# Kernel tuning notes

Measured on AMD Instinct MI355X. Metric: run time of the kernel, lower is better.

The kernel has to match this reference:

```python
"""One inference step of a 4-layer hybrid streaming encoder trunk (chunk-causal, CHUNK = 64).

Layer i uses token mixer (i mod 3): 0 = differential attention, 1 = multi-scale retention,
2 = causal chunked spatial-gating MLP. Each layer is a single pre-RMSNorm sub-layer whose
mixer branch carries its own SiLU gate path (Mamba-block style widening); there is no
separate channel mixer.

Inputs:
  x_prompt      (BATCH, SEQ, D_MODEL)          first SEQ frames of BATCH new streams (positions 0..SEQ-1)
  x_sample      (DEC_BATCH, DEC_SEQ, D_MODEL)  next frames of DEC_BATCH running streams (positions PAST_LEN..)
  cache_k_attn  (N_A, DEC_BATCH, PAST_LEN, 2*A_HEADS, A_HD)  post-QK-norm, post-rotary keys of diff-attn layers
  cache_v_attn  (N_A, DEC_BATCH, PAST_LEN, A_HEADS, A_VD)    values of diff-attn layers
  state_ret     (N_B, DEC_BATCH, R_HEADS, R_DK, R_DV)        retention recurrent state
  followed by the weights (see setup_inputs).

Output tuple:
  (y_prompt      (BATCH, SEQ, D_MODEL),
   y_sample      (DEC_BATCH, DEC_SEQ, D_MODEL),
   new_k_attn_prompt (N_A, BATCH, SEQ, 2*A_HEADS, A_HD),
   new_v_attn_prompt (N_A, BATCH, SEQ, A_HEADS, A_VD),
   new_k_attn_sample (N_A, DEC_BATCH, DEC_SEQ, 2*A_HEADS, A_HD),
   new_v_attn_sample (N_A, DEC_BATCH, DEC_SEQ, A_HEADS, A_VD),
   new_state_ret_prompt (N_B, BATCH, R_HEADS, R_DK, R_DV),
   new_state_ret_sample (N_B, DEC_BATCH, R_HEADS, R_DK, R_DV),
   new_v_mix_sample (N_C, DEC_BATCH, DEC_SEQ, M_W))   normalised v rows opening a new 128-chunk
"""
import math
import jax, jax.numpy as jnp
from jax import lax

D_MODEL = 2048
BATCH = 1
SEQ = 16384
DEPTH = 4
DEC_BATCH = 8
DEC_SEQ = 64
PAST_LEN = 2048

CHUNK = 64
N_MIXERS = 3
ROPE_THETA = 10000.0
EPS = 1e-6

A_HD = 64
A_VD = 2 * A_HD
A_HEADS = D_MODEL // A_VD
A_W = A_HEADS * A_VD
Q_BLOCK = 128

R_DK = 256
R_HEADS = D_MODEL // R_DK
R_DV = 2 * R_DK
R_QK = R_HEADS * R_DK
R_V = R_HEADS * R_DV

M_CHUNK = 128
M_GROUPS = 8
M_W = 2 * D_MODEL
M_GD = M_W // M_GROUPS

N_A = (DEPTH + 2) // 3
N_B = (DEPTH + 1) // 3
N_C = DEPTH // 3


def rms_norm(x, w):
    xf = x.astype(jnp.float32)
    y = xf * lax.rsqrt(jnp.mean(xf * xf, axis=-1, keepdims=True) + EPS)
    return (y * w.astype(jnp.float32)).astype(x.dtype)


def rms_norm_plain(x):
    xf = x.astype(jnp.float32)
    return xf * lax.rsqrt(jnp.mean(xf * xf, axis=-1, keepdims=True) + EPS)


def split_heads(x, heads):
    return x.reshape(x.shape[:-1] + (heads, x.shape[-1] // heads))


def rope(x, pos):
    d = x.shape[-1]
    inv = ROPE_THETA ** (-jnp.arange(0, d, 2, dtype=jnp.float32) / d)
    ang = pos.astype(jnp.float32)[:, None] * inv[None, :]
    cos = jnp.cos(ang)[None, :, None, :]
    sin = jnp.sin(ang)[None, :, None, :]
    xf = x.astype(jnp.float32)
    x1, x2 = xf[..., : d // 2], xf[..., d // 2:]
    return jnp.concatenate([x1 * cos - x2 * sin, x2 * cos + x1 * sin], axis=-1).astype(x.dtype)


def diff_lambda(lq1, lk1, lq2, lk2, lam_init):
    f = lambda a: a.astype(jnp.float32)
    return jnp.exp(jnp.sum(f(lq1) * f(lk1))) - jnp.exp(jnp.sum(f(lq2) * f(lk2))) + lam_init


def diff_project(h, pos, w_in, q_gain, k_gain):
    z = h @ w_in
    q, k, v, g = jnp.split(z, 4, axis=-1)
    q = rope(rms_norm(split_heads(q, 2 * A_HEADS), q_gain), pos)
    k = rope(rms_norm(split_heads(k, 2 * A_HEADS), k_gain), pos)
    v = split_heads(v, A_HEADS)
    return q, k, v, g


def diff_attend(q, k, v, q_pos, k_pos, lam):
    b, t = q.shape[:2]
    s_len = k.shape[1]
    sc = jnp.einsum('bthd,bshd->bhts', q.astype(jnp.float32), k.astype(jnp.float32)) * (A_HD ** -0.5)
    visible = k_pos[None, :] < ((q_pos // CHUNK + 1) * CHUNK)[:, None]
    sc = jnp.where(visible[None, None], sc, -jnp.inf)
    p = jax.nn.softmax(sc, axis=-1).reshape(b, A_HEADS, 2, t, s_len)
    a = p[:, :, 0] - lam * p[:, :, 1]
    return jnp.einsum('bhts,bshe->bthe', a, v.astype(jnp.float32))


def diff_output(o, g, sub_gain, lam_init, w_out):
    o = rms_norm(o, sub_gain) * (1.0 - lam_init)
    o = o.reshape(o.shape[:2] + (A_W,)).astype(g.dtype) * jax.nn.silu(g)
    return o @ w_out


def diff_attn_prompt(h, pos, w_in, w_out, q_gain, k_gain, lam, lam_init, sub_gain):
    q, k, v, g = diff_project(h, pos, w_in, q_gain, k_gain)
    b, s = h.shape[:2]
    nb = s // Q_BLOCK
    qb = jnp.moveaxis(q.reshape(b, nb, Q_BLOCK, 2 * A_HEADS, A_HD), 1, 0)
    pb = pos.reshape(nb, Q_BLOCK)
    o = lax.map(lambda blk: diff_attend(blk[0], k, v, blk[1], pos, lam), (qb, pb))
    o = jnp.moveaxis(o, 0, 1).reshape(b, s, A_HEADS, A_VD)
    return diff_output(o, g, sub_gain, lam_init, w_out), k, v


def diff_attn_sample(h, pos, k_past, v_past, w_in, w_out, q_gain, k_gain, lam, lam_init, sub_gain):
    q, k, v, g = diff_project(h, pos, w_in, q_gain, k_gain)
    k_all = jnp.concatenate([k_past.astype(k.dtype), k], axis=1)
    v_all = jnp.concatenate([v_past.astype(v.dtype), v], axis=1)
    k_pos = jnp.arange(k_all.shape[1], dtype=jnp.int32)
    o = diff_attend(q, k_all, v_all, pos, k_pos, lam)
    return diff_output(o, g, sub_gain, lam_init, w_out), k, v


def ret_log_gamma():
    return jnp.log1p(-(2.0 ** (-5.0 - jnp.arange(R_HEADS, dtype=jnp.float32))))


def ret_project(h, pos, w_in):
    z = h @ w_in
    q, k, v, g = jnp.split(z, [R_QK, 2 * R_QK, 2 * R_QK + R_V], axis=-1)
    q = rope(split_heads(q, R_HEADS), pos)
    k = rope(split_heads(k, R_HEADS), pos) * (R_DK ** -0.5)
    v = split_heads(v, R_HEADS)
    return q, k, v, g


def retention_chunk(state, q, k, v):
    L = q.shape[1]
    lg = ret_log_gamma()
    idx = jnp.arange(L, dtype=jnp.float32)
    diff = idx[:, None] - idx[None, :]
    decay = jnp.where(diff >= 0, jnp.exp(lg[:, None, None] * jnp.maximum(diff, 0.0)), 0.0)
    qf, kf, vf = q.astype(jnp.float32), k.astype(jnp.float32), v.astype(jnp.float32)
    inner = jnp.einsum('bihd,bjhd->bhij', qf, kf) * decay[None]
    o = jnp.einsum('bhij,bjhe->bihe', inner, vf)
    cross_decay = jnp.exp(lg[None, :] * (idx[:, None] + 1.0))
    o = o + jnp.einsum('bihd,bhde->bihe', qf, state) * cross_decay[None, :, :, None]
    k_decay = jnp.exp(lg[:, None] * (L - 1.0 - idx[None, :]))
    new_state = state * jnp.exp(lg * L)[None, :, None, None] + jnp.einsum('bjhd,bjhe,hj->bhde', kf, vf, k_decay)
    return new_state, o


def ret_output(o, g, w_out):
    o = rms_norm_plain(o)
    o = o.reshape(o.shape[:2] + (R_V,)).astype(g.dtype) * jax.nn.silu(g)
    return o @ w_out


def retention_prompt(h, pos, w_in, w_out):
    q, k, v, g = ret_project(h, pos, w_in)
    b, s = h.shape[:2]
    nc = s // CHUNK
    to_chunks = lambda a: jnp.moveaxis(a.reshape((b, nc, CHUNK) + a.shape[2:]), 1, 0)
    s0 = jnp.zeros((b, R_HEADS, R_DK, R_DV), jnp.float32)
    s_fin, o = lax.scan(lambda st, xs: retention_chunk(st, xs[0], xs[1], xs[2]), s0,
                        (to_chunks(q), to_chunks(k), to_chunks(v)))
    o = jnp.moveaxis(o, 0, 1).reshape(b, s, R_HEADS, R_DV)
    return ret_output(o, g, w_out), s_fin


def retention_sample(h, pos, state, w_in, w_out):
    q, k, v, g = ret_project(h, pos, w_in)
    s_new, o = retention_chunk(state.astype(jnp.float32), q, k, v)
    return ret_output(o, g, w_out), s_new


def cmlp_branch(h, w_in, w_out, v_gain, w_s, b_s, chunk_len):
    z = h @ w_in
    u, v, g = jnp.split(z, 3, axis=-1)
    v = rms_norm(jax.nn.gelu(v), v_gain)
    b, s = h.shape[:2]
    nc = s // chunk_len
    vc = v.reshape(b, nc, chunk_len, M_GROUPS, M_GD)
    w = jnp.tril(w_s[:, :chunk_len, :chunk_len])
    mix = jnp.einsum('gij,bcjgd->bcigd', w, vc) + b_s[:, :chunk_len].T[None, None, :, :, None]
    y = jax.nn.gelu(u) * mix.reshape(b, s, M_W).astype(u.dtype) * jax.nn.silu(g)
    return y @ w_out, v


def setup_inputs(seed: int = 0) -> dict:
    key = jax.random.key(seed)
    ks = jax.random.split(key, 24)
    nrm = lambda k, shape, scale: jax.random.normal(k, shape, jnp.float32) * scale
    gain = lambda k, shape: 1.0 + 0.01 * jax.random.normal(k, shape, jnp.float32)
    return {
        "x_prompt": nrm(ks[0], (BATCH, SEQ, D_MODEL), 1.0),
        "x_sample": nrm(ks[1], (DEC_BATCH, DEC_SEQ, D_MODEL), 1.0),
        "cache_k_attn": nrm(ks[2], (N_A, DEC_BATCH, PAST_LEN, 2 * A_HEADS, A_HD), 1.0),
        "cache_v_attn": nrm(ks[3], (N_A, DEC_BATCH, PAST_LEN, A_HEADS, A_VD), 1.0),
        "state_ret": nrm(ks[4], (N_B, DEC_BATCH, R_HEADS, R_DK, R_DV), 0.1),
        "norm_w": gain(ks[5], (DEPTH, D_MODEL)),
        "a_w_in": nrm(ks[6], (N_A, D_MODEL, 4 * A_W), D_MODEL ** -0.5),
        "a_w_out": nrm(ks[7], (N_A, A_W, D_MODEL), A_W ** -0.5),
        "a_q_gain": gain(ks[8], (N_A, A_HD)),
        "a_k_gain": gain(ks[9], (N_A, A_HD)),
        "a_lam_q1": nrm(ks[10], (N_A, A_HD), 0.1),
        "a_lam_k1": nrm(ks[11], (N_A, A_HD), 0.1),
        "a_lam_q2": nrm(ks[12], (N_A, A_HD), 0.1),
        "a_lam_k2": nrm(ks[13], (N_A, A_HD), 0.1),
        "a_sub_gain": gain(ks[14], (N_A, A_VD)),
        "r_w_in": nrm(ks[15], (N_B, D_MODEL, 2 * R_QK + 2 * R_V), D_MODEL ** -0.5),
        "r_w_out": nrm(ks[16], (N_B, R_V, D_MODEL), R_V ** -0.5),
        "c_w_in": nrm(ks[17], (N_C, D_MODEL, 3 * M_W), D_MODEL ** -0.5),
        "c_w_out": nrm(ks[18], (N_C, M_W, D_MODEL), M_W ** -0.5),
        "c_v_gain": gain(ks[19], (N_C, M_W)),
        "c_w_s": nrm(ks[20], (N_C, M_GROUPS, M_CHUNK, M_CHUNK), M_CHUNK ** -0.5),
        "c_b_s": 1.0 + nrm(ks[21], (N_C, M_GROUPS, M_CHUNK), 0.1),
    }


def reference(x_prompt, x_sample, cache_k_attn, cache_v_attn, state_ret, norm_w,
              a_w_in, a_w_out, a_q_gain, a_k_gain, a_lam_q1, a_lam_k1, a_lam_q2, a_lam_k2, a_sub_gain,
              r_w_in, r_w_out, c_w_in, c_w_out, c_v_gain, c_w_s, c_b_s):
    hp, hs = x_prompt, x_sample
    s_len = x_prompt.shape[1]
    dec_len = x_sample.shape[1]
    past = cache_k_attn.shape[2]
    pos_p = jnp.arange(s_len, dtype=jnp.int32)
    pos_s = past + jnp.arange(dec_len, dtype=jnp.int32)

    kp_l, vp_l, ks_l, vs_l = [], [], [], []
    sp_l, ss_l, vm_l = [], [], []
    for i in range(DEPTH):
        kind = i % N_MIXERS
        j = i // N_MIXERS
        np_in = rms_norm(hp, norm_w[i])
        ns_in = rms_norm(hs, norm_w[i])
        if kind == 0:
            lam_init = 0.8 - 0.6 * math.exp(-0.3 * i)
            lam = diff_lambda(a_lam_q1[j], a_lam_k1[j], a_lam_q2[j], a_lam_k2[j], lam_init)
            yp, kp, vp = diff_attn_prompt(np_in, pos_p, a_w_in[j], a_w_out[j], a_q_gain[j], a_k_gain[j],
                                          lam, lam_init, a_sub_gain[j])
            ys, kn, vn = diff_attn_sample(ns_in, pos_s, cache_k_attn[j], cache_v_attn[j], a_w_in[j], a_w_out[j],
                                          a_q_gain[j], a_k_gain[j], lam, lam_init, a_sub_gain[j])
            kp_l.append(kp); vp_l.append(vp); ks_l.append(kn); vs_l.append(vn)
        elif kind == 1:
            yp, st_p = retention_prompt(np_in, pos_p, r_w_in[j], r_w_out[j])
            ys, st_s = retention_sample(ns_in, pos_s, state_ret[j], r_w_in[j], r_w_out[j])
            sp_l.append(st_p); ss_l.append(st_s)
        else:
            yp, _ = cmlp_branch(np_in, c_w_in[j], c_w_out[j], c_v_gain[j], c_w_s[j], c_b_s[j], M_CHUNK)
            ys, v_s = cmlp_branch(ns_in, c_w_in[j], c_w_out[j], c_v_gain[j], c_w_s[j], c_b_s[j], dec_len)
            vm_l.append(v_s)
        hp = hp + yp.astype(hp.dtype)
        hs = hs + ys.astype(hs.dtype)

    return (hp, hs, jnp.stack(kp_l), jnp.stack(vp_l), jnp.stack(ks_l), jnp.stack(vs_l),
            jnp.stack(sp_l), jnp.stack(ss_l), jnp.stack(vm_l))
```

## Files before the change

### kernel.hip

```cpp
#include <hip/hip_runtime.h>
#include <cstdio>
#include <cstdint>

__device__ __forceinline__ int lane_now() { int l; asm volatile("v_mbcnt_lo_u32_b32 %0, -1, 0\n\tv_mbcnt_hi_u32_b32 %0, -1, %0" : "=v"(l)); return l; }
namespace pg8 {
#define PG8_LAS __attribute__((address_space(3)))
typedef unsigned short bf16_t;
typedef short bf16x8 __attribute__((ext_vector_type(8)));
typedef float f32x4 __attribute__((ext_vector_type(4)));
typedef unsigned u32x4 __attribute__((ext_vector_type(4)));
constexpr int BM = 256, BK = 64, HALF = 128, HTB = HALF * BK * 2, STAGE_BYTES = 8 * HTB, NXCD = 8, WGM = 8;

__host__ __device__ __forceinline__ int lds_byte(int r, int c) { const int st = (r >> 4) * 2 + (c >> 5), rr = r & 15, cc = c & 31, ob = rr * 64 + cc * 2; return st * 1024 + (ob ^ (((ob >> 9) & 1) << 5)); }
__host__ __device__ __forceinline__ void stage_rc(int b, int& R, int& C) { const int st = b / 1024, sb = b % 1024, swz = sb ^ (((sb >> 9) & 1) << 5); R = (st >> 1) * 16 + swz / 64; C = (st & 1) * 32 + (swz % 64) / 2; }
__host__ __device__ __forceinline__ int perm32(int rho) { const int n = rho >> 4, i = rho & 15; return 8 * (i >> 2) + 4 * n + (i & 3); }

struct Unit { int pm, pn; const char* a; const char* b; };
struct GemmP { int lda, ldb, nt; };

struct StaticOrder {
    int nM, nN, nwg, G, c; const char* A; const char* B; size_t ta, tb;
    __host__ __device__ void init(int nM_, int nN_, int G_, int c_, const void* A_, const void* B_, int lda, int ldb) { nM = nM_; nN = nN_; nwg = nM * nN; G = G_; c = c_; A = (const char*)A_; B = (const char*)B_; ta = (size_t)BM * lda * 2; tb = (size_t)BM * ldb * 2; }
    __host__ __device__ bool next(int i, Unit& u) const {
        const long L = (long)i * G + c; if (L >= nwg) return false;
        int wgid = (int)L; { const int q = nwg / NXCD, r = nwg % NXCD, xcd = wgid % NXCD, off = wgid / NXCD; wgid = (xcd < r ? xcd * (q + 1) : r * (q + 1) + (xcd - r) * q) + off; }
        const int nig = WGM * nN, gid = wgid / nig, fm = gid * WGM, gsz = (nM - fm) < WGM ? (nM - fm) : WGM;
        u.pm = fm + ((wgid % nig) % gsz); u.pn = (wgid % nig) / gsz; u.a = A + (size_t)u.pm * ta; u.b = B + (size_t)u.pn * tb; return true;
    }
    __device__ __forceinline__ void a_ready(const Unit&) const {}
    __device__ __forceinline__ void done(const Unit&) const {}
};

__device__ __forceinline__ unsigned cvt_pk_bf16(float lo, float hi) { unsigned r; asm volatile("v_cvt_pk_bf16_f32 %0, %1, %2" : "=v"(r) : "v"(lo), "v"(hi)); return r; }

struct EpiStoreBf16 {
    static constexpr int BMODE = 1;
    bf16_t* O; int ldc;
    __device__ __forceinline__ void operator()(const f32x4 (&acc)[2][2][4][2], const Unit& u, int wr, int wc, int fr, int fq) const {
        const int row0 = u.pm * BM + wr * 64 + fr; const int col0 = u.pn * BM + wc * 32 + 8 * fq;
#pragma unroll
        for (int ai = 0; ai < 2; ++ai)
#pragma unroll
            for (int m = 0; m < 4; ++m) { bf16_t* rowp = O + (size_t)(row0 + ai * HALF + m * 16) * ldc + col0;
#pragma unroll
                for (int bj = 0; bj < 2; ++bj) { const f32x4 v0 = acc[ai][bj][m][0], v1 = acc[ai][bj][m][1];
                    u32x4 w; w.x = cvt_pk_bf16(v0[0], v0[1]); w.y = cvt_pk_bf16(v0[2], v0[3]); w.z = cvt_pk_bf16(v1[0], v1[1]); w.w = cvt_pk_bf16(v1[2], v1[3]);
                    *(u32x4*)(rowp + bj * HALF) = w; } }
    }
};
struct EpiResid {
    static constexpr int BMODE = 0;
    const float* base_p; const float* base_s; float* out; int split;
    __device__ __forceinline__ void operator()(const f32x4 (&acc)[2][2][4][2], const Unit& u, int wr, int wc, int fr, int fq) const {
        const int col0 = u.pn * BM + wc * 32 + 4 * fq;
#pragma unroll
        for (int ai = 0; ai < 2; ++ai)
#pragma unroll
            for (int m = 0; m < 4; ++m) { const int r = u.pm * BM + ai * HALF + wr * 64 + m * 16 + fr;
                const float* bp = (r < split) ? base_p + (size_t)r * 2048 : base_s + (size_t)(r - split) * 2048; float* op = out + (size_t)r * 2048;
#pragma unroll
                for (int bj = 0; bj < 2; ++bj)
#pragma unroll
                    for (int n = 0; n < 2; ++n) { const int c = col0 + bj * HALF + n * 16; const f32x4 bs = *(const f32x4*)(bp + c); *(f32x4*)(op + c) = bs + acc[ai][bj][m][n]; }
                if (m & 1) asm volatile("" ::: "memory"); }
    }
};

template <class Epi, class Sched, bool ALIGN_EPI = true>
__device__ __forceinline__ void gemm_phase(PG8_LAS unsigned char* lds, const GemmP g, const Sched& S, const Epi& E, int tid) {
    asm volatile("" : "+v"(tid));
    const int wid = __builtin_amdgcn_readfirstlane(tid >> 6), lane = tid & 63, wr = wid >> 2, wc = wid & 3, fr = lane & 15, fq = lane >> 4;
    const int nt = g.nt;
    unsigned voffA[2], voffB[2];
#pragma unroll
    for (int i = 0; i < 2; ++i) { int R, C; stage_rc(tid * 16 + i * 8192, R, C); const int Rb = Epi::BMODE == 2 ? (64 * (R >> 5) + perm32(R & 31)) : Epi::BMODE == 1 ? ((R & ~31) + perm32(R & 31)) : R;
        voffA[i] = (unsigned)(R * g.lda + C) * 2u; voffB[i] = (unsigned)(Rb * g.ldb + C) * 2u; }
    const size_t kstep = (size_t)(BK * 2);
    const size_t hstepA = (size_t)HALF * g.lda * 2, hstepB = (size_t)(Epi::BMODE == 2 ? 32 : HALF) * g.ldb * 2;
    const unsigned ldsw = (unsigned)wid * 1024u;
    const int aoff = lds_byte(wr * 64 + fr, fq * 8), boff = lds_byte(wc * 32 + fr, fq * 8);
#define PG8_SA(b, h) (((b) * 2 + (h)) * HTB)
#define PG8_SB(b, h) ((4 + (b) * 2 + (h)) * HTB)
#define PG8_STAGE(bufoff, gbase, voff) do { _Pragma("unroll") for (int _i = 0; _i < 2; ++_i) \
        __builtin_amdgcn_global_load_lds((const unsigned*)((const char*)(gbase) + (voff)[_i]), (PG8_LAS unsigned*)(lds + (bufoff) + ldsw + _i * 8192), 16, 0, 0); } while (0)
#define PG8_LDA(dst, b, h) do { _Pragma("unroll") for (int m = 0; m < 4; ++m) _Pragma("unroll") for (int k = 0; k < 2; ++k) dst[m][k] = *(const PG8_LAS bf16x8*)(lds + PG8_SA(b, h) + aoff + m * 2048 + k * 1024); } while (0)
#define PG8_LDB(dst, b, h) do { _Pragma("unroll") for (int n = 0; n < 2; ++n) _Pragma("unroll") for (int k = 0; k < 2; ++k) dst[n][k] = *(const PG8_LAS bf16x8*)(lds + PG8_SB(b, h) + boff + n * 2048 + k * 1024); } while (0)
#define PG8_MMA(ai, bj, At, Bt) do { __builtin_amdgcn_s_setprio(1); _Pragma("unroll") for (int m = 0; m < 4; ++m) _Pragma("unroll") for (int n = 0; n < 2; ++n) _Pragma("unroll") for (int k = 0; k < 2; ++k) \
        acc[ai][bj][m][n] = __builtin_amdgcn_mfma_f32_16x16x32_bf16(Bt[n][k], At[m][k], acc[ai][bj][m][n], 0, 0, 0); __builtin_amdgcn_s_setprio(0); } while (0)
#define PG8_WAIT_V(n) asm volatile("s_waitcnt vmcnt(" #n ")" ::: "memory")
#define PG8_WAIT_L(n) asm volatile("s_waitcnt lgkmcnt(" #n ")" ::: "memory")
#define PG8_BAR __builtin_amdgcn_s_barrier()
#define PG8_SCHED __builtin_amdgcn_sched_barrier(0)
    Unit cur, nxt; int ui = 0;
    if (!S.next(0, cur)) return;
    f32x4 acc[2][2][4][2];
#pragma unroll
    for (int a = 0; a < 2; ++a)
#pragma unroll
        for (int b = 0; b < 2; ++b)
#pragma unroll
            for (int m = 0; m < 4; ++m)
#pragma unroll
                for (int n = 0; n < 2; ++n) acc[a][b][m][n] = (f32x4){0.f, 0.f, 0.f, 0.f};
    bf16x8 At[4][2], B0[2][2], B1[2][2];
    const char* cA = cur.a; const char* cB = cur.b;
    S.a_ready(cur);
    PG8_STAGE(PG8_SB(0, 0), cB, voffB); PG8_STAGE(PG8_SB(0, 1), cB + hstepB, voffB); PG8_STAGE(PG8_SA(0, 0), cA, voffA); PG8_STAGE(PG8_SA(0, 1), cA + hstepA, voffA);
    if (wr == 1) PG8_BAR;
    PG8_WAIT_V(2); PG8_BAR;
    PG8_STAGE(PG8_SB(1, 0), cB + kstep, voffB); PG8_STAGE(PG8_SA(1, 0), cA + kstep, voffA); PG8_STAGE(PG8_SB(1, 1), cB + hstepB + kstep, voffB);
    PG8_WAIT_V(6); PG8_BAR;
    for (;;) {
        const bool has_next = S.next(ui + 1, nxt);
        const char* nA = has_next ? nxt.a : cA; const char* nB = has_next ? nxt.b : cB;
        for (int t = 0; t < nt; t += 2) {
            const bool last = (t == nt - 2);
            const char* a1 = cA + (size_t)(t + 1) * kstep;
            const char* a2 = last ? nA : cA + (size_t)(t + 2) * kstep; const char* b2 = last ? nB : cB + (size_t)(t + 2) * kstep;
            const char* a3 = a2 + kstep; const char* b3 = b2 + kstep;
            if (last && has_next) S.a_ready(nxt);
            PG8_LDB(B0, 0, 0); PG8_LDB(B1, 0, 1); PG8_SCHED; PG8_LDA(At, 0, 0); PG8_STAGE(PG8_SA(1, 1), a1 + hstepA, voffA);
            PG8_WAIT_V(8); PG8_WAIT_L(0); PG8_BAR; PG8_MMA(0, 0, At, B0); PG8_MMA(0, 1, At, B1); PG8_BAR; PG8_SCHED;
            PG8_LDA(At, 0, 1); PG8_STAGE(PG8_SB(0, 0), b2, voffB); PG8_STAGE(PG8_SB(0, 1), b2 + hstepB, voffB); PG8_STAGE(PG8_SA(0, 0), a2, voffA);
            PG8_WAIT_V(8); PG8_WAIT_L(0); PG8_BAR; PG8_MMA(1, 0, At, B0); PG8_MMA(1, 1, At, B1); PG8_BAR; PG8_SCHED;
            PG8_LDB(B0, 1, 0); PG8_LDB(B1, 1, 1); PG8_SCHED; PG8_LDA(At, 1, 0); PG8_STAGE(PG8_SA(0, 1), a2 + hstepA, voffA);
            PG8_WAIT_V(8); PG8_WAIT_L(0); PG8_BAR; PG8_MMA(0, 0, At, B0); PG8_MMA(0, 1, At, B1); PG8_BAR; PG8_SCHED;
            PG8_LDA(At, 1, 1); PG8_STAGE(PG8_SB(1, 0), b3, voffB); PG8_STAGE(PG8_SB(1, 1), b3 + hstepB, voffB); PG8_STAGE(PG8_SA(1, 0), a3, voffA);
            PG8_WAIT_V(8); PG8_WAIT_L(0); PG8_BAR; PG8_MMA(1, 0, At, B0); PG8_MMA(1, 1, At, B1); PG8_BAR; PG8_SCHED;
        }
        if constexpr (ALIGN_EPI) { if (wr == 0) PG8_BAR; }
        E(acc, cur, wr, wc, fr, fq); S.done(cur);
        if (!has_next) break;
#pragma unroll
        for (int a = 0; a < 2; ++a)
#pragma unroll
            for (int b = 0; b < 2; ++b)
#pragma unroll
                for (int m = 0; m < 4; ++m)
#pragma unroll
                    for (int n = 0; n < 2; ++n) acc[a][b][m][n] = (f32x4){0.f, 0.f, 0.f, 0.f};
        cur = nxt; cA = nA; cB = nB; ++ui;
        if constexpr (ALIGN_EPI) { if (wr == 1) PG8_BAR; }
    }
    PG8_WAIT_V(0);
    if constexpr (!ALIGN_EPI) { if (wr == 0) PG8_BAR; }
    PG8_BAR;
#undef PG8_SA
#undef PG8_SB
#undef PG8_STAGE
#undef PG8_LDA
#undef PG8_LDB
#undef PG8_MMA
#undef PG8_WAIT_V
#undef PG8_WAIT_L
#undef PG8_BAR
#undef PG8_SCHED
}
}

constexpr int NWAVES = 8, NTHR = 512;
constexpr int DM = 2048, MP = 16384, MS = 512, MT = MP + MS, PAST = 2048, DECL = 64, NB = 8;
constexpr int KCROWS = PAST + DECL;
constexpr float EPS = 1e-6f;
constexpr float LOG2E = 1.4426950408889634f;
constexpr float C2 = 0.125f * LOG2E;

enum { I_XP = 0, I_XS, I_CK, I_CV, I_SR, I_NW, I_AWIN, I_AWOUT, I_AQG, I_AKG, I_LQ1, I_LK1, I_LQ2, I_LK2, I_ASG, I_RWIN, I_RWOUT, I_CWIN, I_CWOUT, I_CVG, I_CWS, I_CBS, N_IN };
constexpr size_t O_YP = 0, O_YS = O_YP + (size_t)MP * DM, O_KP = O_YS + (size_t)MS * DM, O_VP = O_KP + 2 * (size_t)MP * DM, O_KS = O_VP + 2 * (size_t)MP * DM, O_VS = O_KS + 2 * (size_t)MS * DM,
                 O_SP = O_VS + 2 * (size_t)MS * DM, O_SS = O_SP + (size_t)8 * 256 * 512, O_VM = O_SS + (size_t)NB * 8 * 256 * 512, O_END = O_VM + (size_t)MS * 4096;

constexpr size_t MiB = 1u << 20;
constexpr size_t WS_CTL = 0, CTL_ZERO_BYTES = 1 * MiB;
constexpr size_t WS_WAIN0 = 8 * MiB, WS_WAOUT0 = 40 * MiB, WS_WRIN = 48 * MiB, WS_WROUT = 96 * MiB, WS_WCIN = 112 * MiB, WS_WCOUT = 160 * MiB, WS_WAIN1 = 176 * MiB, WS_WAOUT1 = 208 * MiB;
constexpr size_t WS_XN = 216 * MiB, WS_Z = 282 * MiB;
constexpr size_t WS_QS = 546 * MiB, WS_KP = 612 * MiB, WS_VP = 676 * MiB, WS_KC = 740 * MiB, WS_VC = 806 * MiB, WS_AOA = 872 * MiB;
constexpr size_t WS_KT = 112 * MiB, WS_RG = 282 * MiB, WS_QP = 414 * MiB, WS_KN = 546 * MiB, WS_VS = 612 * MiB, WS_ORET = 900 * MiB;
constexpr size_t WS_GU = 282 * MiB, WS_SG = 414 * MiB, WS_GVT = 546 * MiB, WS_WM = 678 * MiB, WS_SSQ = 744 * MiB, WS_GVS = 752 * MiB;
constexpr size_t WS_GA = 282 * MiB;
constexpr size_t WS_KVX = 184 * MiB;
constexpr size_t WS_TABR = 1040 * MiB, WS_TABA = 1056 * MiB, WS_END = 1060 * MiB;

#define GAS __attribute__((address_space(1)))
#define LAS __attribute__((address_space(3)))
typedef unsigned short bf16;
typedef unsigned v4u __attribute__((ext_vector_type(4)));
typedef unsigned v2u __attribute__((ext_vector_type(2)));
typedef float f32x4 __attribute__((ext_vector_type(4)));
typedef GAS unsigned gu32;
#define RLX_AGENT __ATOMIC_RELAXED, __HIP_MEMORY_SCOPE_AGENT
#define LDS_WAIT() asm volatile("s_waitcnt lgkmcnt(0)" ::: "memory")
#define VM_WAIT() asm volatile("s_waitcnt vmcnt(0)" ::: "memory")
__device__ __forceinline__ unsigned f2bf(float f) { unsigned u = __builtin_bit_cast(unsigned, f); return (u + 0x7fffu + ((u >> 16) & 1u)) >> 16; }
__device__ __forceinline__ unsigned pk2(float lo, float hi) { return f2bf(lo) | (f2bf(hi) << 16); }
__device__ __forceinline__ float bf2f(unsigned short b) { return __builtin_bit_cast(float, (unsigned)b << 16); }
__device__ __forceinline__ float bflo(unsigned w) { return __builtin_bit_cast(float, w << 16); }
__device__ __forceinline__ float bfhi(unsigned w) { return __builtin_bit_cast(float, w & 0xffff0000u); }
__device__ __forceinline__ float silu_f(float x) { return x / (1.f + __expf(-x)); }
__device__ __forceinline__ float gelu_tanh_f(float x) { const float u = 0.7978845608028654f * (x + 0.044715f * x * x * x); return x / (1.f + __expf(-2.f * u)); }
__device__ __forceinline__ float wave_sum(float v) {
#pragma unroll
    for (int o = 1; o < 64; o <<= 1) v += __shfl_xor(v, o);
    return v;
}
__device__ __forceinline__ void rope_cs(int pos, int i, int nf, float& c, float& s) {
    const float inv = exp2f(-(float)i / (float)nf * 13.287712379549449f);
    const double a = (double)pos * (double)inv * 0.15915494309189535;
    const float r = (float)(a - floor(a));
    c = __builtin_amdgcn_cosf(r); s = __builtin_amdgcn_sinf(r);
}

#define XB_TMO      128
#define XB_XCNT(j)  (256  + 64 * (j))
#define XB_XSUB(j)  (1280 + 64 * (j))
#define XB_XGEN(j)  (2304 + 64 * (j))
#define XB_TOP      3328
#define XB_TOPGEN   3392
#define XCD_BAR_WORDS 3456
#define XB_SPIN_CAP (1u << 22)
__device__ __forceinline__ unsigned xb_ld(unsigned* p)              { return __hip_atomic_load(p, __ATOMIC_RELAXED, __HIP_MEMORY_SCOPE_AGENT); }
__device__ __forceinline__ unsigned xb_add(unsigned* p, unsigned v) { return __hip_atomic_fetch_add(p, v, __ATOMIC_RELAXED, __HIP_MEMORY_SCOPE_AGENT); }
__device__ __forceinline__ unsigned xb_xcc_id() { return (unsigned)__builtin_amdgcn_s_getreg((3 << 11) | 20) & 0xFu; }
#define XB_SPIN(cond, bar) do { unsigned _sp = 0; while (cond) { __builtin_amdgcn_s_sleep(1); \
    if ((++_sp & 255u) == 0u) { if (xb_ld(&(bar)[XB_TMO])) break; if (_sp > XB_SPIN_CAP) { atomicAdd(&(bar)[XB_TMO], 1u); break; } } } } while (0)
struct XcdBarrier { unsigned* bar; unsigned x; volatile LAS unsigned* st; };
__device__ __forceinline__ XcdBarrier xcd_barrier_post(unsigned* bar, volatile LAS unsigned* st) {
    XcdBarrier b; b.bar = bar; b.x = xb_xcc_id(); b.st = st;
    if (threadIdx.x == 0) (void)xb_add(&bar[XB_XCNT(b.x)], 1u);
    return b;
}
__device__ __forceinline__ void xcd_barrier_complete(unsigned* bar, unsigned x, unsigned& nloc, unsigned& nx) {
    const unsigned G = gridDim.x * gridDim.y * gridDim.z;
    unsigned sum, cnt, mine, sp = 0u;
    for (;;) {
        sum = 0u; cnt = 0u; mine = 0u;
#pragma unroll
        for (unsigned j = 0; j < 16; ++j) { const unsigned c = xb_ld(&bar[XB_XCNT(j)]); sum += c; cnt += (c > 0u) ? 1u : 0u; mine = (j == x) ? c : mine; }
        if (sum == G) break;
        __builtin_amdgcn_s_sleep(1);
        if ((++sp & 255u) == 0u) { if (xb_ld(&bar[XB_TMO])) break; if (sp > XB_SPIN_CAP) { atomicAdd(&bar[XB_TMO], 1u); break; } }
    }
    nloc = mine > 0u ? mine : 1u; nx = cnt > 0u ? cnt : 1u;
}
__device__ __forceinline__ void xcd_barrier(const XcdBarrier& b, bool leader) {
    asm volatile("s_waitcnt vmcnt(0)" ::: "memory");
    __syncthreads();
    if (leader) {
        unsigned* bar = b.bar;
        __builtin_amdgcn_s_waitcnt(0);
        unsigned nloc = b.st[0], nx = b.st[1];
        if (nloc == 0u) { xcd_barrier_complete(bar, b.x, nloc, nx); b.st[0] = nloc; b.st[1] = nx; }
        const unsigned old = xb_add(&bar[XB_XSUB(b.x)], 1u);
        const unsigned gen = old / nloc;
        if (old + 1u == (gen + 1u) * nloc) {
            __builtin_amdgcn_fence(__ATOMIC_RELEASE, "agent");
            asm volatile("s_waitcnt vmcnt(0)" ::: "memory");
            const unsigned og = xb_add(&bar[XB_TOP], 1u);
            const unsigned tg = og / nx;
            if (og + 1u == (tg + 1u) * nx) xb_add(&bar[XB_TOPGEN], 1u);
            else XB_SPIN(xb_ld(&bar[XB_TOPGEN]) == tg, bar);
            __builtin_amdgcn_fence(__ATOMIC_ACQUIRE, "agent");
            xb_add(&bar[XB_XGEN(b.x)], 1u);
            asm volatile("s_waitcnt vmcnt(0)" ::: "memory");
        } else {
            XB_SPIN(xb_ld(&bar[XB_XGEN(b.x)]) == gen, bar);
            __builtin_amdgcn_fence(__ATOMIC_ACQUIRE, "agent");
            asm volatile("s_waitcnt vmcnt(0)" ::: "memory");
        }
    }
    __syncthreads();
}

constexpr int RING_OFF = 0, RING_BYTES = 139264;
constexpr int MISC_OFF = RING_BYTES;
constexpr int LDS_BYTES = 147456;
struct Args { const float* in[N_IN]; float* out; unsigned char* ws; int ph_lo, ph_hi; };
struct Frame {
    LAS unsigned char* lds; int tid, lane, wave, G, bid;
    const float* const* in; float* out; unsigned char* ws;
};

__device__ __forceinline__ void p0_transpose_item(const float* W, int K, int N, bf16* WT, LAS float* scr, int item, int lane) {
    const int nblk = N / 32, kb = item / nblk, nb = item % nblk, k0 = 64 * kb, n0 = 32 * nb;
#pragma unroll 8
    for (int i = 0; i < 32; ++i) { const int kk = 2 * i + (lane >> 5); scr[kk * 33 + (lane & 31)] = W[(size_t)(k0 + kk) * N + n0 + (lane & 31)]; }
    LDS_WAIT(); asm volatile("" ::: "memory");
    const int c = lane & 7;
#pragma unroll
    for (int j = 0; j < 4; ++j) { const int n = (lane >> 3) + 8 * j; const LAS float* s = scr + (8 * c) * 33 + n;
        v4u o; o.x = pk2(s[0 * 33], s[1 * 33]); o.y = pk2(s[2 * 33], s[3 * 33]); o.z = pk2(s[4 * 33], s[5 * 33]); o.w = pk2(s[6 * 33], s[7 * 33]);
        *(GAS v4u*)(WT + (size_t)(n0 + n) * K + k0 + 8 * c) = o; }
    LDS_WAIT(); asm volatile("" ::: "memory");
}
__device__ __forceinline__ void transpose_weight(Frame& F, const float* W, int K, int N, bf16* WT) {
    LAS float* scr = (LAS float*)(F.lds + RING_OFF + F.wave * 16384);
    const int gw = F.bid * NWAVES + F.wave, NGW = F.G * NWAVES, nitems = (K / 64) * (N / 32);
    for (int it = gw; it < nitems; it += NGW) p0_transpose_item(W, K, N, WT, scr, it, F.lane);
}
__device__ __forceinline__ void norm_rows(Frame& F, const float* src_p, const float* src_s, const float* w, bf16* XN) {
    const int gw = F.bid * NWAVES + F.wave, NGW = F.G * NWAVES;
    for (int m = gw; m < MT; m += NGW) {
        const float* xrow = (m < MP) ? src_p + (size_t)m * DM : src_s + (size_t)(m - MP) * DM;
        const GAS f32x4* xr = (const GAS f32x4*)xrow + F.lane; const GAS f32x4* wr = (const GAS f32x4*)w + F.lane;
        f32x4 v[8]; float s = 0.f;
#pragma unroll
        for (int j = 0; j < 8; ++j) { v[j] = xr[64 * j]; s += (v[j].x * v[j].x + v[j].y * v[j].y) + (v[j].z * v[j].z + v[j].w * v[j].w); }
        const float rstd = 1.f / sqrtf(wave_sum(s) * (1.f / DM) + EPS);
        GAS v2u* o8 = (GAS v2u*)(XN + (size_t)m * DM) + F.lane;
#pragma unroll
        for (int j = 0; j < 8; ++j) { const f32x4 g = wr[64 * j]; v2u o; o.x = pk2(v[j].x * rstd * g.x, v[j].y * rstd * g.y); o.y = pk2(v[j].z * rstd * g.z, v[j].w * rstd * g.w); o8[64 * j] = o; }
    }
}
__device__ __forceinline__ void cache_cvt(Frame& F, const float* ck, const float* cv, bf16* KC, bf16* VC) {
    const size_t nvec = (size_t)NB * PAST * DM / 4;
    const size_t gt = (size_t)F.bid * NTHR + F.tid, NG = (size_t)F.G * NTHR;
    for (size_t i = gt; i < 2 * nvec; i += NG) {
        const bool isv = i >= nvec; const size_t e = (isv ? i - nvec : i) * 4;
        const size_t brow = e / DM, col = e % DM, b = brow / PAST, t = brow % PAST;
        const f32x4 x = *(const GAS f32x4*)((isv ? cv : ck) + e);
        v2u o; o.x = pk2(x.x, x.y); o.y = pk2(x.z, x.w);
        *(GAS v2u*)((isv ? VC : KC) + ((b * KCROWS + t) * DM + col)) = o;
    }
}
__device__ __forceinline__ int tw_chunks(int K, int N) { return (K / 64) * (N / 32) / 64; }
__device__ __forceinline__ void tw_run(Frame& F, const float* W, int K, int N, bf16* WT, int c) {
    LAS float* scr = (LAS float*)(F.lds + RING_OFF + F.wave * 16384);
#pragma unroll 1
    for (int i = 0; i < 8; ++i) p0_transpose_item(W, K, N, WT, scr, c * 64 + F.wave * 8 + i, F.lane);
}
constexpr int CC_CHUNKS = 2 * (NB * PAST * DM / 4) / 8192;
__device__ __forceinline__ void cc_run(Frame& F, const float* ck, const float* cv, bf16* KC, bf16* VC, int c) {
    const size_t nvec = (size_t)NB * PAST * DM / 4;
#pragma unroll 4
    for (int k = 0; k < 16; ++k) { const size_t i = (size_t)c * 8192 + k * NTHR + F.tid;
        const bool isv = i >= nvec; const size_t e = (isv ? i - nvec : i) * 4; const size_t brow = e / DM, col = e % DM, b = brow / PAST, t = brow % PAST;
        const f32x4 x = *(const GAS f32x4*)((isv ? cv : ck) + e); v2u o; o.x = pk2(x.x, x.y); o.y = pk2(x.z, x.w);
        *(GAS v2u*)((isv ? VC : KC) + ((b * KCROWS + t) * DM + col)) = o; }
}
constexpr int TR_CHUNKS = MP * 128 / 8192;
__device__ __forceinline__ void tr_run(Frame& F, float* tab, int c) {
#pragma unroll 1
    for (int k = 0; k < 16; ++k) { const size_t e = (size_t)c * 8192 + k * NTHR + F.tid; float cs, sn; rope_cs((int)(e >> 7), (int)(e & 127), 128, cs, sn); tab[2 * e] = cs; tab[2 * e + 1] = sn; }
}
__device__ __forceinline__ int row_pos(int row) { return row < MP ? row : PAST + ((row - MP) & 63); }

struct EpiAIn {
    static constexpr int BMODE = 2;
    pg8::bf16_t *Qs, *KP, *VP, *KC, *VC, *GA; float *okp, *ovp, *oks, *ovs; const float* tab; const float* qg; const float* kg;
    __device__ __forceinline__ void operator()(const pg8::f32x4 (&acc)[2][2][4][2], const pg8::Unit& u, int wr, int wc, int fr, int fq) const {
        { const int l_ = lane_now(); fr = l_ & 15; fq = l_ >> 4; }
        const int pn = u.pn, pm = u.pm, typ = pn >> 3, cl = ((pn & 7) * 4 + wc) * 64 + 8 * fq;
        float g1[8], g2[8];
        if (typ < 2) { const float* gp = (typ == 0 ? qg : kg) + 8 * fq; const pg8::f32x4 a = *(const pg8::f32x4*)gp, b = *(const pg8::f32x4*)(gp + 4), c = *(const pg8::f32x4*)(gp + 32), d = *(const pg8::f32x4*)(gp + 36);
#pragma unroll
            for (int e = 0; e < 4; ++e) { g1[e] = a[e]; g1[4 + e] = b[e]; g2[e] = c[e]; g2[4 + e] = d[e]; } }
#pragma unroll
        for (int ai = 0; ai < 2; ++ai)
#pragma unroll
            for (int m = 0; m < 4; ++m) {
                const int i = ai * 128 + wr * 64 + m * 16 + fr; const size_t row = (size_t)pm * 256 + i;
                float x1[8], x2[8];
#pragma unroll
                for (int e = 0; e < 4; ++e) { x1[e] = acc[ai][0][m][0][e]; x1[4 + e] = acc[ai][0][m][1][e]; x2[e] = acc[ai][1][m][0][e]; x2[4 + e] = acc[ai][1][m][1][e]; }
                size_t drow; pg8::bf16_t* dk; pg8::bf16_t* dv; float* fk; float* fv;
                if (pm < 64) { drow = row; dk = KP; dv = VP; fk = okp + row * DM; fv = ovp + row * DM; }
                else { const int s_ = (int)(row - MP); drow = (size_t)(s_ >> 6) * KCROWS + PAST + (s_ & 63); dk = KC; dv = VC; fk = oks + (size_t)s_ * DM; fv = ovs + (size_t)s_ * DM; }
                if (typ < 2) {
                    float ss = 0.f;
#pragma unroll
                    for (int k = 0; k < 8; ++k) ss += x1[k] * x1[k] + x2[k] * x2[k];
                    ss += __shfl_xor(ss, 16); ss += __shfl_xor(ss, 32);
                    const float rstd = 1.f / sqrtf(ss * (1.f / 64.f) + EPS);
                    const int pos = pm < 64 ? (int)row : PAST + (i & 63);
                    const float* tp = tab + ((size_t)pos * 32 + 8 * fq) * 2; float o1[8], o2[8];
#pragma unroll
                    for (int q4 = 0; q4 < 4; ++q4) { const pg8::f32x4 t = *(const pg8::f32x4*)(tp + 4 * q4);
#pragma unroll
                        for (int z = 0; z < 2; ++z) { const int k = 2 * q4 + z; const float c = t[2 * z], s = t[2 * z + 1], y1 = x1[k] * rstd * g1[k], y2 = x2[k] * rstd * g2[k]; o1[k] = y1 * c - y2 * s; o2[k] = y2 * c + y1 * s; } }
                    if (typ == 0) { v4u w1, w2;
                        w1.x = pk2(o1[0] * C2, o1[1] * C2); w1.y = pk2(o1[2] * C2, o1[3] * C2); w1.z = pk2(o1[4] * C2, o1[5] * C2); w1.w = pk2(o1[6] * C2, o1[7] * C2);
                        w2.x = pk2(o2[0] * C2, o2[1] * C2); w2.y = pk2(o2[2] * C2, o2[3] * C2); w2.z = pk2(o2[4] * C2, o2[5] * C2); w2.w = pk2(o2[6] * C2, o2[7] * C2);
                        *(v4u*)(Qs + row * DM + cl) = w1; *(v4u*)(Qs + row * DM + cl + 32) = w2;
                    } else { v4u w1, w2;
                        w1.x = pk2(o1[0], o1[1]); w1.y = pk2(o1[2], o1[3]); w1.z = pk2(o1[4], o1[5]); w1.w = pk2(o1[6], o1[7]);
                        w2.x = pk2(o2[0], o2[1]); w2.y = pk2(o2[2], o2[3]); w2.z = pk2(o2[4], o2[5]); w2.w = pk2(o2[6], o2[7]);
                        *(v4u*)(dk + drow * DM + cl) = w1; *(v4u*)(dk + drow * DM + cl + 32) = w2;
                        *(pg8::f32x4*)(fk + cl) = (pg8::f32x4){o1[0], o1[1], o1[2], o1[3]}; *(pg8::f32x4*)(fk + cl + 4) = (pg8::f32x4){o1[4], o1[5], o1[6], o1[7]};
                        *(pg8::f32x4*)(fk + cl + 32) = (pg8::f32x4){o2[0], o2[1], o2[2], o2[3]}; *(pg8::f32x4*)(fk + cl + 36) = (pg8::f32x4){o2[4], o2[5], o2[6], o2[7]}; }
                } else { v4u w1, w2;
                    w1.x = pk2(x1[0], x1[1]); w1.y = pk2(x1[2], x1[3]); w1.z = pk2(x1[4], x1[5]); w1.w = pk2(x1[6], x1[7]);
                    w2.x = pk2(x2[0], x2[1]); w2.y = pk2(x2[2], x2[3]); w2.z = pk2(x2[4], x2[5]); w2.w = pk2(x2[6], x2[7]);
                    if (typ == 2) { *(v4u*)(dv + drow * DM + cl) = w1; *(v4u*)(dv + drow * DM + cl + 32) = w2;
                        *(pg8::f32x4*)(fv + cl) = (pg8::f32x4){x1[0], x1[1], x1[2], x1[3]}; *(pg8::f32x4*)(fv + cl + 4) = (pg8::f32x4){x1[4], x1[5], x1[6], x1[7]};
                        *(pg8::f32x4*)(fv + cl + 32) = (pg8::f32x4){x2[0], x2[1], x2[2], x2[3]}; *(pg8::f32x4*)(fv + cl + 36) = (pg8::f32x4){x2[4], x2[5], x2[6], x2[7]}; }
                    else { *(v4u*)(GA + row * DM + cl) = w1; *(v4u*)(GA + row * DM + cl + 32) = w2; }
                }
                if (m & 1) asm volatile("" ::: "memory");
            }
    }
};
__device__ __forceinline__ void attn_table(Frame& F, float* tab) {
    const size_t gt = (size_t)F.bid * NTHR + F.tid, NG = (size_t)F.G * NTHR;
    for (size_t e = gt; e < (size_t)MP * 32; e += NG) { float c, s; rope_cs((int)(e >> 5), (int)(e & 31), 32, c, s); tab[2 * e] = c; tab[2 * e + 1] = s; }
}
namespace dattn {
typedef short bf16x8 __attribute__((ext_vector_type(8)));
typedef short s16x4 __attribute__((ext_vector_type(4)));
typedef short v4i16_t __attribute__((ext_vector_type(4)));
typedef float f32x16 __attribute__((ext_vector_type(16)));
typedef unsigned u32x4 __attribute__((ext_vector_type(4)));
typedef __attribute__((address_space(3))) const char* lds_cptr;
constexpr int RINGB = 98304, WSF_OFF = RINGB, XCHB = 18432, STP = 144;
__device__ __forceinline__ int crow(int r, int hi) { return (r & 3) + 8 * (r >> 2) + 4 * hi; }
__device__ __forceinline__ void glds16(const void* gsrc, unsigned lds_dst) { unsigned keep;
    asm volatile("s_mov_b32 %0, m0\n\ts_mov_b32 m0, %2\n\ts_nop 0\n\tglobal_load_lds_dwordx4 %1, off\n\ts_mov_b32 m0, %0" : "=&s"(keep) : "v"(gsrc), "s"(lds_dst) : "memory"); }
typedef float f32x2_t __attribute__((ext_vector_type(2))); typedef __bf16 bf16x2_t __attribute__((ext_vector_type(2)));
__device__ __forceinline__ unsigned cvtpk_s(float lo, float hi) { f32x2_t v = {lo, hi}; bf16x2_t b = __builtin_convertvector(v, bf16x2_t); return __builtin_bit_cast(unsigned, b); }
#define DA_WAIT_BAR(N) asm volatile("s_waitcnt vmcnt(" #N ") lgkmcnt(0)\n\ts_barrier" ::: "memory")
__device__ __forceinline__ s16x4 vtr(lds_cptr p) { return __builtin_bit_cast(s16x4, __builtin_amdgcn_ds_read_tr16_b64_v4i16((__attribute__((address_space(3))) v4i16_t*)p)); }
struct Unit { const bf16* Q; const bf16* K; const bf16* V; const bf16* G; bf16* AO; int NT; int full; int dma0; };

constexpr int KSLOT = 16384, VSLOT = 16384, VRING = 3 * KSLOT;
#define DA_SBAR() __builtin_amdgcn_sched_barrier(0)
#define DA_PIN(x) asm volatile("" : "+v"(x))
#define DA_MFMA(a, b, c) __builtin_amdgcn_mfma_f32_32x32x16_bf16(a, b, c, 0, 0, 0)
template <bool QK, bool PV, int VAR>
__device__ __forceinline__ void step(lds_cptr kpn, lds_cptr vp, const bf16x8 (&qr)[4], bf16x8 (&kf)[8], f32x16 (&o)[4], u32x4 (&pw)[4], float& l_reg) {
    f32x16 C0 = f32x16{}, C1 = f32x16{};
    s16x4 vlo[4], vhi[4];
#define DA_FOFF(f) ((((f) & 3) * 4096) + (((f) >> 2) * 1024))
#pragma unroll
    for (int a = 0; a < 8; ++a) {
        if constexpr (PV) { if (a >= 4) { if (VAR != 4) { vlo[a - 4] = vtr(vp + DA_FOFF(a - 4)); vhi[a - 4] = vtr(vp + DA_FOFF(a - 4) + 512); } else { vlo[a - 4] = s16x4{1, 2, 3, 4}; vhi[a - 4] = s16x4{5, 6, 7, 8}; } DA_SBAR(); } }
        if constexpr (QK) {
            if (a & 1) C1 = (a < 2) ? DA_MFMA(kf[a], qr[a >> 1], f32x16{}) : DA_MFMA(kf[a], qr[a >> 1], C1);
            else       C0 = (a < 2) ? DA_MFMA(kf[a], qr[a >> 1], f32x16{}) : DA_MFMA(kf[a], qr[a >> 1], C0);
            DA_SBAR();
        }
    }
    u32x4 pwn[4]; pwn[0] = u32x4{}; pwn[1] = u32x4{}; pwn[2] = u32x4{}; pwn[3] = u32x4{};
    float s0 = 0.f, s1 = 0.f;
#pragma unroll
    for (int p = 0; p < 16; ++p) {
        if constexpr (PV) {
            const bf16x8 vf = (bf16x8){vlo[p & 3][0], vlo[p & 3][1], vlo[p & 3][2], vlo[p & 3][3], vhi[p & 3][0], vhi[p & 3][1], vhi[p & 3][2], vhi[p & 3][3]};
            if (VAR != 3) o[p & 3] = DA_MFMA(__builtin_bit_cast(bf16x8, pw[p >> 2]), vf, o[p & 3]); else { o[p & 3][0] += __builtin_bit_cast(float, (int)vf[0] | ((int)vf[4] << 16)); }
            if (p < 12 && VAR != 4) { vlo[p & 3] = vtr(vp + DA_FOFF(p + 4)); vhi[p & 3] = vtr(vp + DA_FOFF(p + 4) + 512); }
        }
        if constexpr (QK) {
            float e0, e1;
            if (VAR == 2) { if (p < 8) { e0 = C0[2 * p]; e1 = C0[2 * p + 1]; } else { e0 = C1[2 * p - 16]; e1 = C1[2 * p - 15]; } }
            else if (p < 8) { e0 = __builtin_amdgcn_exp2f(C0[2 * p]); e1 = __builtin_amdgcn_exp2f(C0[2 * p + 1]); }
            else       { e0 = __builtin_amdgcn_exp2f(C1[2 * p - 16]); e1 = __builtin_amdgcn_exp2f(C1[2 * p - 15]); }
            s0 += e0; s1 += e1; pwn[p >> 2][p & 3] = cvtpk_s(e0, e1);
            DA_PIN(s0); DA_PIN(s1); DA_PIN(pwn[p >> 2]);
            if (p >= 8 && VAR != 6) { const int j = p - 8; kf[j] = *(const __attribute__((address_space(3))) bf16x8*)(kpn + (j >> 1) * 2048 + (j & 1) * 512); }
        }
        DA_SBAR();
    }
    if constexpr (QK) { l_reg += s0 + s1; pw[0] = pwn[0]; pw[1] = pwn[1]; pw[2] = pwn[2]; pw[3] = pwn[3]; }
#undef DA_FOFF
}

template <int VAR>
__device__ __forceinline__ void attn_unit(const Unit& u, char* shm, float lam, float one_m_li, const float* sub_gain, int tid) {
    asm volatile("" : "+v"(tid));
    const int lane = tid & 63, r32 = lane & 31, hi = lane >> 5; const int wid = __builtin_amdgcn_readfirstlane(tid >> 6), s = wid >> 2, g = wid & 3;
    const int NT = u.NT; const int wt = u.full ? (g < 2 ? NT - 1 : NT) : (g < 2 ? NT : 0);
    const unsigned lds0 = (unsigned)(uintptr_t)shm;
    float* wsf = (float*)(shm + WSF_OFF) + wid * 64;
    const bf16* ksrc = u.K + (long)lane * DM + wid * 8;
    const bf16* vsrc = u.V + (long)(16 * (wid & 3) + (lane >> 2)) * DM + (wid >> 2) * 32 + (lane & 3) * 8;
    const unsigned kdst = lds0 + wid * 1024, vdst = lds0 + VRING + wid * 1024;
#define DA_DMA_K(t, slot) do { const int tt_ = u.dma0 ? 0 : (t) < NT ? (t) : NT - 1; const bf16* kp_ = ksrc + (long)tt_ * 64 * DM; \
        glds16(kp_, (unsigned)__builtin_amdgcn_readfirstlane(kdst + (slot) * KSLOT)); glds16(kp_ + 64, (unsigned)__builtin_amdgcn_readfirstlane(kdst + 8192 + (slot) * KSLOT)); } while (0)
#define DA_DMA_V(t, slot) do { const int tt_ = u.dma0 ? 0 : (t) < NT ? (t) : NT - 1; const bf16* vp_ = vsrc + (long)tt_ * 64 * DM; \
        glds16(vp_, (unsigned)__builtin_amdgcn_readfirstlane(vdst + (slot) * VSLOT)); glds16(vp_ + 64, (unsigned)__builtin_amdgcn_readfirstlane(vdst + 8192 + (slot) * VSLOT)); } while (0)
    const lds_cptr shm3 = (lds_cptr)shm;
    const lds_cptr kp0 = shm3 + s * 8192 + hi * 1024 + r32 * 16;
    const lds_cptr vp0 = shm3 + VRING + ((lane >> 4) & 1) * 32 + (lane & 3) * 8 + (4 * hi + ((lane & 15) >> 2)) * 64;
    DA_DMA_K(0, 0); DA_DMA_K(1, 1); DA_DMA_K(2, 2); DA_DMA_V(0, 0);
    bf16x8 qr[4];
    { const bf16* Qw = u.Q + (long)(32 * g + r32) * DM + s * 64;
#pragma unroll
      for (int d0 = 0; d0 < 4; ++d0) qr[d0] = (wt > 0) ? *reinterpret_cast<const bf16x8*>(Qw + d0 * 16 + hi * 8) : (bf16x8){0, 0, 0, 0, 0, 0, 0, 0}; }
    asm volatile("" : "+v"(qr[0]), "+v"(qr[1]), "+v"(qr[2]), "+v"(qr[3]));
    f32x16 o[4]; o[0] = f32x16{}; o[1] = f32x16{}; o[2] = f32x16{}; o[3] = f32x16{};
    float l_reg = 0.f;
    u32x4 pw[4]; pw[0] = u32x4{}; pw[1] = u32x4{}; pw[2] = u32x4{}; pw[3] = u32x4{};
    DA_WAIT_BAR(0);
    bf16x8 kf[8];
#pragma unroll
    for (int j = 0; j < 8; ++j) kf[j] = *(const __attribute__((address_space(3))) bf16x8*)(kp0 + (j >> 1) * 2048 + (j & 1) * 512);
    int ks_cur = 0  , vs_prev = 2  ;
#define DA_TOP(t) \
        DA_WAIT_BAR(4);                                          \
        const int ks_next = (ks_cur == 2) ? 0 : ks_cur + 1, vs_cur = (vs_prev == 2) ? 0 : vs_prev + 1, vs_next = (vs_cur == 2) ? 0 : vs_cur + 1; \
        if (VAR != 7) { DA_DMA_K((t) + 3, ks_cur); DA_DMA_V((t) + 1, vs_next); }       \
        const lds_cptr kpn = kp0 + ks_next * KSLOT; const lds_cptr vp = vp0 + vs_prev * VSLOT; (void)kpn; (void)vp
#define DA_ROT() do { ks_cur = ks_next; vs_prev = vs_cur; } while (0)
    int t = 0;
    { DA_TOP(0); if (wt > 0) step<true, false, VAR>(kpn, vp, qr, kf, o, pw, l_reg); DA_ROT(); t = 1; }
    for (; t < wt; ++t) { DA_TOP(t); step<true, true, VAR>(kpn, vp, qr, kf, o, pw, l_reg); DA_ROT(); }
    if (wt > 0) { DA_TOP(t); step<false, true, VAR>(kpn, vp, qr, kf, o, pw, l_reg); DA_ROT(); ++t; }
    for (; t <= NT; ++t) { DA_TOP(t); DA_ROT(); }
#undef DA_TOP
#undef DA_ROT
    { auto rr = __builtin_amdgcn_permlane32_swap(__float_as_uint(l_reg), __float_as_uint(l_reg), false, false); l_reg = __uint_as_float(rr[0]) + __uint_as_float(rr[1]); }
    if (hi == 0) wsf[r32] = l_reg;
    DA_WAIT_BAR(0);
    float rli[16];
#pragma unroll
    for (int r = 0; r < 16; ++r) { const float lq = wsf[crow(r, hi)]; rli[r] = (s == 0 ? 1.f : -lam) / lq; }
    int le = lane; asm volatile("" : "+v"(le));
    const int r32e = le & 31, hie = le >> 5;
    float* xch = (float*)(shm + g * XCHB);
    if (s == 1 && wt > 0) {
#pragma unroll
        for (int db = 0; db < 4; ++db)
#pragma unroll
            for (int r = 0; r < 16; ++r) xch[(db * 16 + r) * 64 + le] = o[db][r] * rli[r];
    }
    DA_WAIT_BAR(0);
    if (s == 0 && wt > 0) {
#pragma unroll
        for (int db = 0; db < 4; ++db)
#pragma unroll
            for (int r = 0; r < 16; ++r) o[db][r] = o[db][r] * rli[r] + xch[(db * 16 + r) * 64 + le];
        asm volatile("s_waitcnt lgkmcnt(0)" ::: "memory");
#pragma unroll
        for (int db = 0; db < 4; ++db)
#pragma unroll
            for (int r = 0; r < 16; ++r) xch[crow(r, hie) * STP + 32 * db + r32e] = o[db][r];
        asm volatile("s_waitcnt lgkmcnt(0)" ::: "memory");
        const int row = le >> 1, half = le & 1;
        float v[64]; float ss = 0.f;
#pragma unroll
        for (int k = 0; k < 16; ++k) { const f32x4 x = *(const f32x4*)(xch + row * STP + half * 64 + 4 * k); v[4 * k] = x.x; v[4 * k + 1] = x.y; v[4 * k + 2] = x.z; v[4 * k + 3] = x.w; ss += (x.x * x.x + x.y * x.y) + (x.z * x.z + x.w * x.w); }
        ss += __shfl_xor(ss, 1);
        const float sc = one_m_li / sqrtf(ss * (1.f / 128.f) + EPS);
        const bf16* gp = u.G + (long)(32 * g + row) * DM + half * 64; bf16* op = u.AO + (long)(32 * g + row) * DM + half * 64; const float* sg = sub_gain + half * 64;
#pragma unroll
        for (int k = 0; k < 8; ++k) { const v4u g4 = *(const v4u*)(gp + 8 * k); const f32x4 ga = *(const f32x4*)(sg + 8 * k), gb = *(const f32x4*)(sg + 8 * k + 4);
            const float gg[8] = {bflo(g4.x), bfhi(g4.x), bflo(g4.y), bfhi(g4.y), bflo(g4.z), bfhi(g4.z), bflo(g4.w), bfhi(g4.w)};
            const float gn[8] = {ga.x, ga.y, ga.z, ga.w, gb.x, gb.y, gb.z, gb.w}; float y[8];
#pragma unroll
            for (int e = 0; e < 8; ++e) y[e] = v[8 * k + e] * sc * gn[e] * silu_f(gg[e]);
            v4u w; w.x = pk2(y[0], y[1]); w.y = pk2(y[2], y[3]); w.z = pk2(y[4], y[5]); w.w = pk2(y[6], y[7]);
            *(v4u*)(op + 8 * k) = w; }
    }
    DA_WAIT_BAR(0);
#undef DA_DMA_K
#undef DA_DMA_V
}
}
template <int VAR = 0>
__device__ __forceinline__ void attn_fast(Frame& F, const bf16* Qs, const bf16* KP, const bf16* VP, const bf16* KC, const bf16* VC, const bf16* GA  , bf16* AO,
                                          float lam, float one_m_li, const float* sub_gain, int dma0 = 0) {
    const int NU = 2048 + 16 * NB;
    const bool xcd = (F.G == 256);
    for (int i = 0;; ++i) {
        int qb, h, b = -1;
        if (xcd) { const int x = F.bid & 7, r = F.bid >> 3;
            if (i < 8) { h = x + 8 * (i >> 2); qb = 127 - ((i & 3) * 32 + ((i & 1) ? 31 - r : r)); }
            else if (i == 8 && r < 16) { h = x + 8 * (r >> 3); b = r & 7; qb = 0; }
            else break;
        } else { const int idx = i * F.G + ((i & 1) ? F.G - 1 - F.bid : F.bid); if (idx >= NU) break;
            if (idx < 2048) { qb = 127 - (idx >> 4); h = idx & 15; } else { const int j = idx - 2048; b = j >> 4; h = j & 15; qb = 0; } }
        dattn::Unit u; u.dma0 = dma0;
        if (b < 0) { const long row0 = 128L * qb;
            u.Q = Qs + row0 * DM + h * 128; u.K = KP + h * 128; u.V = VP + h * 128; u.G = GA + row0 * DM + h * 128; u.AO = AO + row0 * DM + h * 128; u.NT = 2 * qb + 2; u.full = 1; }
        else { const long row0 = MP + 64L * b;
            u.Q = Qs + row0 * DM + h * 128; u.K = KC + (long)b * KCROWS * DM + h * 128; u.V = VC + (long)b * KCROWS * DM + h * 128; u.G = GA + row0 * DM + h * 128; u.AO = AO + row0 * DM + h * 128; u.NT = KCROWS / 64; u.full = 0; }
        dattn::attn_unit<VAR>(u, (char*)F.lds + RING_OFF, lam, one_m_li, sub_gain, F.tid);
    }
}
constexpr int RBLK = 72;
__device__ __forceinline__ float ret_lg2(int h) { return log2f(1.f - exp2f(-5.f - (float)h)); }
struct EpiRet {
    static constexpr int BMODE = 0;
    pg8::bf16_t* QP; pg8::bf16_t* KN; pg8::bf16_t* KT; pg8::bf16_t* VS; pg8::bf16_t* RG; const float* tab;
    __device__ __forceinline__ void operator()(const pg8::f32x4 (&acc)[2][2][4][2], const pg8::Unit& u, int wr, int wc, int fr, int fq) const {
        { const int l_ = lane_now(); fr = l_ & 15; fq = l_ >> 4; }
        const int pn = u.pn, pm = u.pm;
#pragma unroll
        for (int ai = 0; ai < 2; ++ai)
#pragma unroll
            for (int m = 0; m < 4; ++m) {
                const int i = ai * 128 + wr * 64 + m * 16 + fr; const size_t row = (size_t)pm * 256 + i;
                const int J = pm < 64 ? pm : 64 + 4 * (pm - 64) + (i >> 6), jj = pm < 64 ? i : (i & 63), pos = pm < 64 ? (int)row : PAST + (i & 63);
                if (pn < 16) {
                    const int h = pn & 7; const bool isk = pn >= 8; const float sc = isk ? 0.0625f : 1.f;
#pragma unroll
                    for (int n = 0; n < 2; ++n) { const int c1 = wc * 32 + n * 16 + 4 * fq;
                        const pg8::f32x4 t0 = *(const pg8::f32x4*)(tab + ((size_t)pos * 128 + c1) * 2), t1 = *(const pg8::f32x4*)(tab + ((size_t)pos * 128 + c1) * 2 + 4);
                        const pg8::f32x4 x1 = acc[ai][0][m][n], x2 = acc[ai][1][m][n];
                        const float cs[4] = {t0[0], t0[2], t1[0], t1[2]}, sn[4] = {t0[1], t0[3], t1[1], t1[3]}; float o1[4], o2[4];
#pragma unroll
                        for (int e = 0; e < 4; ++e) { o1[e] = (x1[e] * cs[e] - x2[e] * sn[e]) * sc; o2[e] = (x2[e] * cs[e] + x1[e] * sn[e]) * sc; }
                        v2u w1, w2; w1.x = pk2(o1[0], o1[1]); w1.y = pk2(o1[2], o1[3]); w2.x = pk2(o2[0], o2[1]); w2.y = pk2(o2[2], o2[3]);
                        if (!isk) { pg8::bf16_t* p = QP + row * 4096 + h * 512 + 256 + c1; *(v2u*)p = w1; *(v2u*)(p + 128) = w2; }
                        else { pg8::bf16_t* p = KN + row * 2048 + h * 256 + c1; *(v2u*)p = w1; *(v2u*)(p + 128) = w2;
                            pg8::bf16_t* t = KT + ((size_t)(J * 8 + h) * 256 + c1) * 256 + jj;
#pragma unroll
                            for (int e = 0; e < 4; ++e) { t[(size_t)e * 256] = (pg8::bf16_t)f2bf(o1[e]); t[(size_t)(128 + e) * 256] = (pg8::bf16_t)f2bf(o2[e]); } } }
                } else if (pn < 32) {
                    const int h = (pn - 16) >> 1, half = (pn - 16) & 1; const float f = exp2f(-(float)(1 + jj) * ret_lg2(h));
#pragma unroll
                    for (int bj = 0; bj < 2; ++bj)
#pragma unroll
                        for (int n = 0; n < 2; ++n) { const int dv = half * 256 + bj * 128 + wc * 32 + n * 16 + 4 * fq; pg8::bf16_t* t = VS + ((size_t)(J * 8 + h) * 512 + dv) * 512 + jj;
#pragma unroll
                            for (int e = 0; e < 4; ++e) t[(size_t)e * 512] = (pg8::bf16_t)f2bf(acc[ai][bj][m][n][e] * f); }
                } else {
#pragma unroll
                    for (int bj = 0; bj < 2; ++bj)
#pragma unroll
                        for (int n = 0; n < 2; ++n) { const int c = (pn - 32) * 256 + bj * 128 + wc * 32 + n * 16 + 4 * fq; const pg8::f32x4 x = acc[ai][bj][m][n];
                            v2u w; w.x = pk2(x[0], x[1]); w.y = pk2(x[2], x[3]); *(v2u*)(RG + row * 4096 + c) = w; }
                }
            }
    }
};
__device__ __forceinline__ size_t ret_row0(int J) { return J < 64 ? (size_t)256 * J : (size_t)MP + 64 * (J - 64); }
struct RetQKOrder {
    int G, c; const char* QP; const char* KN;
    __device__ __forceinline__ bool next(int i, pg8::Unit& u) const { const int L = i * G + c; if (L >= RBLK * 8) return false; const int J = L >> 3, h = L & 7; const size_t r0 = ret_row0(J);
        u.pm = J; u.pn = h; u.a = QP + (r0 * 4096 + h * 512 + 256) * 2; u.b = KN + (r0 * 2048 + h * 256) * 2; return true; }
    __device__ __forceinline__ void a_ready(const pg8::Unit&) const {}
    __device__ __forceinline__ void done(const pg8::Unit&) const {}
};
struct EpiRetQK {
    static constexpr int BMODE = 1;
    pg8::bf16_t* QP;
    __device__ __forceinline__ void operator()(const pg8::f32x4 (&acc)[2][2][4][2], const pg8::Unit& u, int wr, int wc, int fr, int fq) const {
        { const int l_ = lane_now(); fr = l_ & 15; fq = l_ >> 4; }
        const int J = u.pm, h = u.pn, nv = J < 64 ? 256 : 64; const size_t r0 = ret_row0(J);
#pragma unroll
        for (int ai = 0; ai < 2; ++ai)
#pragma unroll
            for (int m = 0; m < 4; ++m) { const int i = ai * 128 + wr * 64 + m * 16 + fr;
                if (i < nv) {
#pragma unroll
                    for (int bj = 0; bj < 2; ++bj) { const int j0 = bj * 128 + wc * 32 + 8 * fq; const pg8::f32x4 v0 = acc[ai][bj][m][0], v1 = acc[ai][bj][m][1]; float x[8] = {v0[0], v0[1], v0[2], v0[3], v1[0], v1[1], v1[2], v1[3]};
#pragma unroll
                        for (int k = 0; k < 8; ++k) x[k] = (j0 + k <= i) ? x[k] : 0.f;
                        v4u w; w.x = pk2(x[0], x[1]); w.y = pk2(x[2], x[3]); w.z = pk2(x[4], x[5]); w.w = pk2(x[6], x[7]);
                        *(v4u*)(QP + (r0 + i) * 4096 + h * 512 + j0) = w; } } }
    }
};
struct RetOOrder {
    int G, c; const char* QP; const char* VS;
    __device__ __forceinline__ bool next(int i, pg8::Unit& u) const { const int L = i * G + c; if (L >= RBLK * 16) return false; const int J = L >> 4, r = L & 15, h = r >> 1, half = r & 1; const size_t r0 = ret_row0(J);
        u.pm = J; u.pn = r; u.a = QP + (r0 * 4096 + h * 512) * 2; u.b = VS + (((size_t)(J * 8 + h) * 512 + half * 256) * 512) * 2; return true; }
    __device__ __forceinline__ void a_ready(const pg8::Unit&) const {}
    __device__ __forceinline__ void done(const pg8::Unit&) const {}
};
struct EpiRetO {
    static constexpr int BMODE = 1;
    pg8::bf16_t* O;
    __device__ __forceinline__ void operator()(const pg8::f32x4 (&acc)[2][2][4][2], const pg8::Unit& u, int wr, int wc, int fr, int fq) const {
        { const int l_ = lane_now(); fr = l_ & 15; fq = l_ >> 4; }
        const int J = u.pm, h = u.pn >> 1, half = u.pn & 1, nv = J < 64 ? 256 : 64; const size_t r0 = ret_row0(J); const float lg = ret_lg2(h);
#pragma unroll
        for (int ai = 0; ai < 2; ++ai)
#pragma unroll
            for (int m = 0; m < 4; ++m) { const int i = ai * 128 + wr * 64 + m * 16 + fr;
                if (i < nv) { const float f = exp2f((float)(i + 1) * lg);
#pragma unroll
                    for (int bj = 0; bj < 2; ++bj) { const int j0 = bj * 128 + wc * 32 + 8 * fq; const pg8::f32x4 v0 = acc[ai][bj][m][0] * f, v1 = acc[ai][bj][m][1] * f;
                        v4u w; w.x = pk2(v0[0], v0[1]); w.y = pk2(v0[2], v0[3]); w.z = pk2(v1[0], v1[1]); w.w = pk2(v1[2], v1[3]);
                        *(v4u*)(O + (r0 + i) * 4096 + h * 512 + half * 256 + j0) = w; } } }
    }
};
struct RetKVOrder {
    int G, c; const char* VS; const char* KT;
    __device__ __forceinline__ bool next(int i, pg8::Unit& u) const { const int L = i * G + c; if (L >= RBLK * 16) return false; const int J = L >> 4, r = L & 15, h = r >> 1, half = r & 1;
        u.pm = J; u.pn = r; u.a = VS + (((size_t)(J * 8 + h) * 512 + half * 256) * 512) * 2; u.b = KT + ((size_t)(J * 8 + h) * 256 * 256) * 2; return true; }
    __device__ __forceinline__ void a_ready(const pg8::Unit&) const {}
    __device__ __forceinline__ void done(const pg8::Unit&) const {}
};
struct EpiRetKV {
    static constexpr int BMODE = 1;
    pg8::bf16_t* VS; pg8::bf16_t* KVX;
    __device__ __forceinline__ void operator()(const pg8::f32x4 (&acc)[2][2][4][2], const pg8::Unit& u, int wr, int wc, int fr, int fq) const {
        { const int l_ = lane_now(); fr = l_ & 15; fq = l_ >> 4; }
        const int J = u.pm, h = u.pn >> 1, half = u.pn & 1;
        pg8::bf16_t* base; int pitch;
        if (J < 63) { base = VS + ((size_t)((J + 1) * 8 + h) * 512 + half * 256) * 512 + 256; pitch = 512; }
        else { base = KVX + ((size_t)((J - 63) * 8 + h) * 512 + half * 256) * 256; pitch = 256; }
#pragma unroll
        for (int ai = 0; ai < 2; ++ai)
#pragma unroll
            for (int m = 0; m < 4; ++m) { pg8::bf16_t* rowp = base + (size_t)(ai * 128 + wr * 64 + m * 16 + fr) * pitch + wc * 32 + 8 * fq;
#pragma unroll
                for (int bj = 0; bj < 2; ++bj) { const pg8::f32x4 v0 = acc[ai][bj][m][0], v1 = acc[ai][bj][m][1];
                    v4u w; w.x = pk2(v0[0], v0[1]); w.y = pk2(v0[2], v0[3]); w.z = pk2(v1[0], v1[1]); w.w = pk2(v1[2], v1[3]);
                    *(v4u*)(rowp + bj * 128) = w; } }
    }
};
__device__ __forceinline__ void ret_scan(Frame& F, bf16* VS, const bf16* KVX, const float* state_in, float* osp, float* oss) {
    const int gt = F.bid * NTHR + F.tid;
    for (int c = gt; c < 8 * 512 * 32; c += F.G * NTHR) {
        const int h = c >> 14, dv = (c >> 5) & 511, dk0 = (c & 31) * 8; const float lg = ret_lg2(h), g256 = exp2f(256.f * lg), g64 = exp2f(64.f * lg);
        float S[8];
#pragma unroll
        for (int k = 0; k < 8; ++k) S[k] = 0.f;
        bf16* slot = VS + ((size_t)h * 512 + dv) * 512 + 256 + dk0;
        *(v4u*)slot = (v4u){0u, 0u, 0u, 0u};
        v4u nx = *(const v4u*)(slot + (size_t)8 * 512 * 512);
        for (int J = 1; J < 64; ++J) {
            const v4u kv = nx; bf16* sj = slot + (size_t)J * 8 * 512 * 512;
            if (J < 63) nx = *(const v4u*)(sj + (size_t)8 * 512 * 512);
            const float x[8] = {bflo(kv.x), bfhi(kv.x), bflo(kv.y), bfhi(kv.y), bflo(kv.z), bfhi(kv.z), bflo(kv.w), bfhi(kv.w)};
#pragma unroll
            for (int k = 0; k < 8; ++k) S[k] = (S[k] + x[k]) * g256;
            v4u w; w.x = pk2(S[0], S[1]); w.y = pk2(S[2], S[3]); w.z = pk2(S[4], S[5]); w.w = pk2(S[6], S[7]);
            *(v4u*)sj = w;
        }
        { const v4u kv = *(const v4u*)(KVX + ((size_t)h * 512 + dv) * 256 + dk0);
          const float x[8] = {bflo(kv.x), bfhi(kv.x), bflo(kv.y), bfhi(kv.y), bflo(kv.z), bfhi(kv.z), bflo(kv.w), bfhi(kv.w)};
#pragma unroll
          for (int k = 0; k < 8; ++k) osp[((size_t)h * 256 + dk0 + k) * 512 + dv] = (S[k] + x[k]) * g256; }
    }
    for (int c = gt; c < NB * 8 * 512 * 32; c += F.G * NTHR) {
        const int dv = c & 511, dk0 = ((c >> 9) & 31) * 8, h = (c >> 14) & 7, b = c >> 17; const float g64 = exp2f(64.f * ret_lg2(h));
        const float* si = state_in + (((size_t)b * 8 + h) * 256 + dk0) * 512 + dv; float* so = oss + (((size_t)b * 8 + h) * 256 + dk0) * 512 + dv;
        const v4u kv = *(const v4u*)(KVX + ((size_t)((1 + b) * 8 + h) * 512 + dv) * 256 + dk0);
        const float x[8] = {bflo(kv.x), bfhi(kv.x), bflo(kv.y), bfhi(kv.y), bflo(kv.z), bfhi(kv.z), bflo(kv.w), bfhi(kv.w)}; float s0[8];
#pragma unroll
        for (int k = 0; k < 8; ++k) s0[k] = si[(size_t)k * 512];
        v4u w; w.x = pk2(s0[0], s0[1]); w.y = pk2(s0[2], s0[3]); w.z = pk2(s0[4], s0[5]); w.w = pk2(s0[6], s0[7]);
        *(v4u*)(VS + ((size_t)((64 + b) * 8 + h) * 512 + dv) * 512 + 256 + dk0) = w;
#pragma unroll
        for (int k = 0; k < 8; ++k) so[(size_t)k * 512] = (s0[k] + x[k]) * g64;
    }
}
__device__ __forceinline__ void ret_zero_pad(Frame& F, bf16* VS) {
    const size_t gt = (size_t)F.bid * NTHR + F.tid, NG = (size_t)F.G * NTHR, n = (size_t)NB * 8 * 512 * 24;
    for (size_t i = gt; i < n; i += NG) { const size_t rowi = i / 24, c = i % 24; *(v4u*)(VS + ((size_t)64 * 8 * 512 + rowi) * 512 + 64 + c * 8) = (v4u){0u, 0u, 0u, 0u}; }
}
__device__ __forceinline__ void ret_table(Frame& F, float* tab) {
    const size_t gt = (size_t)F.bid * NTHR + F.tid, NG = (size_t)F.G * NTHR;
    for (size_t e = gt; e < (size_t)MP * 128; e += NG) { float c, s; rope_cs((int)(e >> 7), (int)(e & 127), 128, c, s); tab[2 * e] = c; tab[2 * e + 1] = s; }
}
__device__ __forceinline__ void r_out(Frame& F, bf16* O, const bf16* RG) {
    const int gw = F.bid * NWAVES + F.wave, NGW = F.G * NWAVES, lane = F.lane;
    for (int it = gw; it < MT * 8; it += NGW) {
        const int row = it >> 3, h = it & 7; const size_t off = (size_t)row * 4096 + h * 512 + lane * 8;
        const v4u o4 = *(const v4u*)(O + off), g4 = *(const v4u*)(RG + off);
        float o[8] = {bflo(o4.x), bfhi(o4.x), bflo(o4.y), bfhi(o4.y), bflo(o4.z), bfhi(o4.z), bflo(o4.w), bfhi(o4.w)};
        const float g[8] = {bflo(g4.x), bfhi(g4.x), bflo(g4.y), bfhi(g4.y), bflo(g4.z), bfhi(g4.z), bflo(g4.w), bfhi(g4.w)};
        float ss = 0.f;
#pragma unroll
        for (int k = 0; k < 8; ++k) ss += o[k] * o[k];
        const float rstd = 1.f / sqrtf(wave_sum(ss) * (1.f / 512.f) + EPS);
#pragma unroll
        for (int k = 0; k < 8; ++k) o[k] = o[k] * rstd * silu_f(g[k]);
        v4u w; w.x = pk2(o[0], o[1]); w.y = pk2(o[2], o[3]); w.z = pk2(o[4], o[5]); w.w = pk2(o[6], o[7]);
        *(v4u*)(O + off) = w;
    }
}
struct EpiCIn {
    static constexpr int BMODE = 0;
    pg8::bf16_t* GU; pg8::bf16_t* GVT; pg8::bf16_t* SG; pg8::bf16_t* GVS; float* SSQ;
    __device__ __forceinline__ void operator()(const pg8::f32x4 (&acc)[2][2][4][2], const pg8::Unit& u, int wr, int wc, int fr, int fq) const {
        { const int l_ = lane_now(); fr = l_ & 15; fq = l_ >> 4; }
        const int pn = u.pn, pm = u.pm, typ = pn >> 4, pt = pn & 15;
#pragma unroll
        for (int ai = 0; ai < 2; ++ai)
#pragma unroll
            for (int m = 0; m < 4; ++m) {
                const int i = ai * 128 + wr * 64 + m * 16 + fr; const size_t row = (size_t)pm * 256 + i; float ss = 0.f;
#pragma unroll
                for (int bj = 0; bj < 2; ++bj)
#pragma unroll
                    for (int n = 0; n < 2; ++n) { const int c = pt * 256 + bj * 128 + wc * 32 + n * 16 + 4 * fq; const pg8::f32x4 x = acc[ai][bj][m][n]; float y[4];
                        if (typ == 2) {
#pragma unroll
                            for (int e = 0; e < 4; ++e) y[e] = silu_f(x[e]);
                            v2u w; w.x = pk2(y[0], y[1]); w.y = pk2(y[2], y[3]); *(v2u*)(SG + row * 4096 + c) = w;
                        } else {
#pragma unroll
                            for (int e = 0; e < 4; ++e) y[e] = gelu_tanh_f(x[e]);
                            v2u w; w.x = pk2(y[0], y[1]); w.y = pk2(y[2], y[3]);
                            if (typ == 0) *(v2u*)(GU + row * 4096 + c) = w;
                            else { ss += (y[0] * y[0] + y[1] * y[1]) + (y[2] * y[2] + y[3] * y[3]);
                                pg8::bf16_t* t = GVT + ((size_t)pm * 4096 + c) * 256 + i;
                                t[0] = (pg8::bf16_t)(w.x & 0xffffu); t[256] = (pg8::bf16_t)(w.x >> 16); t[512] = (pg8::bf16_t)(w.y & 0xffffu); t[768] = (pg8::bf16_t)(w.y >> 16);
                                if (pm >= 64) *(v2u*)(GVS + (row - MP) * 4096 + c) = w; } } }
                if (typ == 1) { ss += __shfl_xor(ss, 16); ss += __shfl_xor(ss, 32); if (fq == 0) SSQ[row * 64 + pt * 4 + wc] = ss; }
                if (m & 1) asm volatile("" ::: "memory");
            }
    }
};
__device__ __forceinline__ void c_prep(Frame& F, const float* SSQ, const float* wsin, const float* vgain, const bf16* GVS, bf16* Wm, float* ovm) {
    LAS float* rs = (LAS float*)(F.lds + RING_OFF);
    const int tid = F.tid;
    for (int it = F.bid; it < 66 * 8; it += F.G) {
        const int J = it >> 3, g = it & 7; const int cl = J < 64 ? 128 : 64;
        __syncthreads();
        if (tid < 256) { const float* p = SSQ + ((size_t)J * 256 + tid) * 64; float s = 0.f;
#pragma unroll
            for (int k = 0; k < 16; ++k) { const f32x4 x = *(const f32x4*)(p + 4 * k); s += (x.x + x.y) + (x.z + x.w); }
            rs[tid] = 1.f / sqrtf(s * (1.f / 4096.f) + EPS); }
        __syncthreads();
        bf16* wm = Wm + (size_t)(J * 8 + g) * 65536;
        for (int e8 = tid; e8 < 8192; e8 += NTHR) { const int i = e8 >> 5, j0 = (e8 & 31) * 8; float y[8];
#pragma unroll
            for (int k = 0; k < 8; ++k) { const int j = j0 + k; const bool on = (i / cl == j / cl) && (j % cl <= i % cl);
                y[k] = on ? wsin[((size_t)g * 128 + (i % cl)) * 128 + (j % cl)] * rs[j] : 0.f; }
            v4u w; w.x = pk2(y[0], y[1]); w.y = pk2(y[2], y[3]); w.z = pk2(y[4], y[5]); w.w = pk2(y[6], y[7]);
            *(v4u*)(wm + i * 256 + j0) = w; }
    }
    const int gw = F.bid * NWAVES + F.wave, NGW = F.G * NWAVES, lane = F.lane;
    for (int r = gw; r < MS; r += NGW) {
        const float rstd = 1.f / sqrtf(wave_sum(SSQ[((size_t)MP + r) * 64 + lane]) * (1.f / 4096.f) + EPS);
#pragma unroll
        for (int k = 0; k < 8; ++k) { const int col = k * 512 + lane * 8; const v4u v4 = *(const v4u*)(GVS + (size_t)r * 4096 + col);
            const f32x4 ga = *(const f32x4*)(vgain + col), gb = *(const f32x4*)(vgain + col + 4);
            float* o = ovm + (size_t)r * 4096 + col;
            *(f32x4*)o = (f32x4){bflo(v4.x) * rstd * ga.x, bfhi(v4.x) * rstd * ga.y, bflo(v4.y) * rstd * ga.z, bfhi(v4.y) * rstd * ga.w};
            *(f32x4*)(o + 4) = (f32x4){bflo(v4.z) * rstd * gb.x, bfhi(v4.z) * rstd * gb.y, bflo(v4.w) * rstd * gb.z, bfhi(v4.w) * rstd * gb.w}; }
    }
}
struct CMixOrder {
    int G, c; const char* Wm; const char* GVT;
    __device__ __forceinline__ bool next(int i, pg8::Unit& u) const { const int L = i * G + c; if (L >= 66 * 16) return false; const int J = L >> 4, nt = L & 15;
        u.pm = J; u.pn = nt; u.a = Wm + ((size_t)(J * 8 + (nt >> 1)) * 65536) * 2; u.b = GVT + (((size_t)J * 4096 + nt * 256) * 256) * 2; return true; }
    __device__ __forceinline__ void a_ready(const pg8::Unit&) const {}
    __device__ __forceinline__ void done(const pg8::Unit&) const {}
};
struct EpiCMix {
    static constexpr int BMODE = 1;
    pg8::bf16_t* GU; const pg8::bf16_t* SG; const float* vgain; const float* bs;
    __device__ __forceinline__ void operator()(const pg8::f32x4 (&acc)[2][2][4][2], const pg8::Unit& u, int wr, int wc, int fr, int fq) const {
        { const int l_ = lane_now(); fr = l_ & 15; fq = l_ >> 4; }
        const int J = u.pm, nt = u.pn, g = nt >> 1, cm = J < 64 ? 127 : 63;
#pragma unroll
        for (int bj = 0; bj < 2; ++bj) { const int c0 = nt * 256 + bj * 128 + wc * 32 + 8 * fq; const f32x4 ga = *(const f32x4*)(vgain + c0), gb = *(const f32x4*)(vgain + c0 + 4);
            const float gn[8] = {ga.x, ga.y, ga.z, ga.w, gb.x, gb.y, gb.z, gb.w};
#pragma unroll
            for (int ai = 0; ai < 2; ++ai)
#pragma unroll
                for (int m = 0; m < 4; ++m) { const int i = ai * 128 + wr * 64 + m * 16 + fr; const size_t off = ((size_t)J * 256 + i) * 4096 + c0; const float b = bs[g * 128 + (i & cm)];
                    const v4u u4 = *(const v4u*)(GU + off), s4 = *(const v4u*)(SG + off); const pg8::f32x4 v0 = acc[ai][bj][m][0], v1 = acc[ai][bj][m][1];
                    const float mx[8] = {v0[0], v0[1], v0[2], v0[3], v1[0], v1[1], v1[2], v1[3]};
                    const float uu[8] = {bflo(u4.x), bfhi(u4.x), bflo(u4.y), bfhi(u4.y), bflo(u4.z), bfhi(u4.z), bflo(u4.w), bfhi(u4.w)};
                    const float sg[8] = {bflo(s4.x), bfhi(s4.x), bflo(s4.y), bfhi(s4.y), bflo(s4.z), bfhi(s4.z), bflo(s4.w), bfhi(s4.w)}; float y[8];
#pragma unroll
                    for (int k = 0; k < 8; ++k) y[k] = uu[k] * (mx[k] * gn[k] + b) * sg[k];
                    v4u w; w.x = pk2(y[0], y[1]); w.y = pk2(y[2], y[3]); w.z = pk2(y[4], y[5]); w.w = pk2(y[6], y[7]);
                    *(v4u*)(GU + off) = w; } }
    }
};
__device__ __forceinline__ float diff_lambda(const float* q1, const float* k1, const float* q2, const float* k2, float lam_init) {
    float a = 0.f, b = 0.f;
    for (int i = 0; i < 64; ++i) { a += q1[i] * k1[i]; b += q2[i] * k2[i]; }
    return expf(a) - expf(b) + lam_init;
}

constexpr int N_PHASES = 21;
__global__ void __launch_bounds__(NTHR, 2) mega(Args args) {
    extern __shared__ __attribute__((aligned(16))) unsigned char lds[];
    Frame F;
    F.lds = (LAS unsigned char*)lds; F.tid = threadIdx.x; F.lane = F.tid & 63; F.wave = __builtin_amdgcn_readfirstlane(F.tid >> 6); F.G = gridDim.x; F.bid = blockIdx.x;
    F.in = args.in; F.out = args.out; F.ws = args.ws;
    unsigned char* ws = args.ws; float* out = args.out;
    bf16* W_AIN[2] = {(bf16*)(ws + WS_WAIN0), (bf16*)(ws + WS_WAIN1)}; bf16* W_AOUT[2] = {(bf16*)(ws + WS_WAOUT0), (bf16*)(ws + WS_WAOUT1)};
    bf16* W_RIN = (bf16*)(ws + WS_WRIN); bf16* W_ROUT = (bf16*)(ws + WS_WROUT); bf16* W_CIN = (bf16*)(ws + WS_WCIN); bf16* W_COUT = (bf16*)(ws + WS_WCOUT);
    bf16* XN = (bf16*)(ws + WS_XN); bf16* Z = (bf16*)(ws + WS_Z);
    bf16* Qs = (bf16*)(ws + WS_QS); bf16* KP = (bf16*)(ws + WS_KP); bf16* VP = (bf16*)(ws + WS_VP); bf16* KC = (bf16*)(ws + WS_KC); bf16* VC = (bf16*)(ws + WS_VC); bf16* AO_A = (bf16*)(ws + WS_AOA);
    bf16* KT = (bf16*)(ws + WS_KT); bf16* RG = (bf16*)(ws + WS_RG); bf16* QP = (bf16*)(ws + WS_QP); bf16* KN = (bf16*)(ws + WS_KN); bf16* VS = (bf16*)(ws + WS_VS); bf16* ORET = (bf16*)(ws + WS_ORET);
    bf16* GU = (bf16*)(ws + WS_GU); bf16* SG = (bf16*)(ws + WS_SG); bf16* GVT = (bf16*)(ws + WS_GVT); bf16* WM = (bf16*)(ws + WS_WM); float* SSQ = (float*)(ws + WS_SSQ); bf16* GVS = (bf16*)(ws + WS_GVS); float* TABR = (float*)(ws + WS_TABR); bf16* KVX = (bf16*)(ws + WS_KVX); float* TABA = (float*)(ws + WS_TABA); bf16* GA = (bf16*)(ws + WS_GA);
    const int lo = args.ph_lo, hi = args.ph_hi;
    volatile LAS unsigned* MISC = (volatile LAS unsigned*)(F.lds + MISC_OFF);
    for (int u = F.tid; u < (LDS_BYTES - MISC_OFF) / 4; u += NTHR) ((LAS unsigned*)(F.lds + MISC_OFF))[u] = 0u;
    __syncthreads();
    XcdBarrier bar = xcd_barrier_post((unsigned*)(ws + WS_CTL) + 4096, MISC + 8);
#define IN(k) (lo <= (k) && (k) < hi)
#define PH_ENTER() do { int t_ = F.wave * 64 + lane_now(); F.tid = t_; F.lane = t_ & 63; } while (0)
    volatile LAS int* DRW = (volatile LAS int*)(F.lds + MISC_OFF + 64);
    unsigned* DCTR = (unsigned*)(ws + WS_CTL) + 8192;
#define DRAIN(ph, total, BODY) do { PH_ENTER(); for (;;) { __syncthreads(); if (F.tid == 0) DRW[0] = (int)atomicAdd(DCTR + 64 * (ph), 1u); __syncthreads(); const int c_ = DRW[0]; if (c_ >= (total)) break; BODY } } while (0)
#define SEAM(k) do { if (IN(k) && IN((k) + 1)) xcd_barrier(bar, F.wave == 0 && lane_now() == 0); } while (0)

#define GEMM_STORE(Aptr, Wptr, NN, KK, Optr) do { pg8::GemmP g{KK, KK, (KK) / 64}; pg8::StaticOrder S; S.init(MT / 256, (NN) / 256, F.G, F.bid, Aptr, Wptr, KK, KK); pg8::EpiStoreBf16 E{(pg8::bf16_t*)(Optr), NN}; \
        pg8::gemm_phase<pg8::EpiStoreBf16, pg8::StaticOrder>(F.lds + RING_OFF, g, S, E, F.tid); } while (0)
#define GEMM_RESID(Aptr, Wptr, KK, BP, BS) do { pg8::GemmP g{KK, KK, (KK) / 64}; pg8::StaticOrder S; S.init(MT / 256, DM / 256, F.G, F.bid, Aptr, Wptr, KK, KK); pg8::EpiResid E{BP, BS, out, MP}; \
        pg8::gemm_phase<pg8::EpiResid, pg8::StaticOrder>(F.lds + RING_OFF, g, S, E, F.tid); } while (0)

    PH_ENTER(); if (IN(0)) {
        transpose_weight(F, args.in[I_AWIN], 2048, 8192, W_AIN[0]); attn_table(F, TABA);
        norm_rows(F, args.in[I_XP], args.in[I_XS], args.in[I_NW], XN);
    }
    SEAM(0);
#define GEMM_AIN(Wptr, J_) do { pg8::GemmP g{2048, 2048, 32}; pg8::StaticOrder S; S.init(MT / 256, 32, F.G, F.bid, XN, Wptr, 2048, 2048); \
        EpiAIn E{Qs, KP, VP, KC, VC, GA, out + O_KP + (size_t)(J_) * MP * DM, out + O_VP + (size_t)(J_) * MP * DM, out + O_KS + (size_t)(J_) * MS * DM, out + O_VS + (size_t)(J_) * MS * DM, TABA, args.in[I_AQG] + 64 * (J_), args.in[I_AKG] + 64 * (J_)}; \
        pg8::gemm_phase<EpiAIn, pg8::StaticOrder>(F.lds + RING_OFF, g, S, E, F.tid); } while (0)
    PH_ENTER(); if (IN(1)) { GEMM_AIN(W_AIN[0], 0);
        const int n0 = CC_CHUNKS, n1 = n0 + tw_chunks(2048, 2048), n2 = n1 + TR_CHUNKS;
        DRAIN(1, n2, if (c_ < n0) cc_run(F, args.in[I_CK], args.in[I_CV], KC, VC, c_); else if (c_ < n1) tw_run(F, args.in[I_AWOUT], 2048, 2048, W_AOUT[0], c_ - n0); else tr_run(F, TABR, c_ - n1);); }
    SEAM(1);
    PH_ENTER(); if (IN(3)) { const float li = 0.8f - 0.6f * expf(-0.3f * 0.f); const float lam = diff_lambda(args.in[I_LQ1], args.in[I_LK1], args.in[I_LQ2], args.in[I_LK2], li);
        attn_fast(F, Qs, KP, VP, KC, VC, GA, AO_A, lam, 1.f - li, args.in[I_ASG]); }
    SEAM(3);
    PH_ENTER(); if (IN(4)) { GEMM_RESID(AO_A, W_AOUT[0], 2048, args.in[I_XP], args.in[I_XS]);
        const int n0 = tw_chunks(2048, 12288), n1 = n0 + tw_chunks(4096, 2048);
        DRAIN(4, n1, if (c_ < n0) tw_run(F, args.in[I_RWIN], 2048, 12288, W_RIN, c_); else tw_run(F, args.in[I_RWOUT], 4096, 2048, W_ROUT, c_ - n0);); }
    SEAM(4);
    PH_ENTER(); if (IN(5)) { norm_rows(F, out + O_YP, out + O_YS, args.in[I_NW] + DM, XN); ret_zero_pad(F, VS); }
    SEAM(5);
    PH_ENTER(); if (IN(6)) { pg8::GemmP g{2048, 2048, 32}; pg8::StaticOrder S; S.init(MT / 256, 48, F.G, F.bid, XN, W_RIN, 2048, 2048); EpiRet E{QP, KN, KT, VS, RG, TABR};
        pg8::gemm_phase<EpiRet, pg8::StaticOrder>(F.lds + RING_OFF, g, S, E, F.tid); }
    SEAM(6);
    PH_ENTER(); if (IN(7)) { { pg8::GemmP g{4096, 2048, 4}; RetQKOrder S{F.G, F.bid, (const char*)QP, (const char*)KN}; EpiRetQK E{QP}; pg8::gemm_phase<EpiRetQK, RetQKOrder>(F.lds + RING_OFF, g, S, E, F.tid); }
        PH_ENTER(); { pg8::GemmP g{512, 256, 4}; RetKVOrder S{F.G, F.bid, (const char*)VS, (const char*)KT}; EpiRetKV E{VS, KVX}; pg8::gemm_phase<EpiRetKV, RetKVOrder>(F.lds + RING_OFF, g, S, E, F.tid); }
        xcd_barrier(bar, F.wave == 0 && lane_now() == 0);
        PH_ENTER(); ret_scan(F, VS, KVX, args.in[I_SR], out + O_SP, out + O_SS); }
    SEAM(7);
    PH_ENTER(); if (IN(8)) { pg8::GemmP g{4096, 512, 8}; RetOOrder S{F.G, F.bid, (const char*)QP, (const char*)VS}; EpiRetO E{ORET}; pg8::gemm_phase<EpiRetO, RetOOrder>(F.lds + RING_OFF, g, S, E, F.tid); }
    SEAM(8);
    PH_ENTER(); if (IN(9)) r_out(F, ORET, RG);
    SEAM(9);
    PH_ENTER(); if (IN(10)) { GEMM_RESID(ORET, W_ROUT, 4096, out + O_YP, out + O_YS);
        const int n0 = tw_chunks(2048, 12288), n1 = n0 + tw_chunks(4096, 2048), n2 = n1 + tw_chunks(2048, 8192), n3 = n2 + tw_chunks(2048, 2048);
        DRAIN(10, n3, if (c_ < n0) tw_run(F, args.in[I_CWIN], 2048, 12288, W_CIN, c_); else if (c_ < n1) tw_run(F, args.in[I_CWOUT], 4096, 2048, W_COUT, c_ - n0);
                      else if (c_ < n2) tw_run(F, args.in[I_AWIN] + (size_t)2048 * 8192, 2048, 8192, W_AIN[1], c_ - n1); else tw_run(F, args.in[I_AWOUT] + (size_t)2048 * 2048, 2048, 2048, W_AOUT[1], c_ - n2);); }
    SEAM(10);
    PH_ENTER(); if (IN(11)) norm_rows(F, out + O_YP, out + O_YS, args.in[I_NW] + 2 * DM, XN);
    SEAM(11);
    PH_ENTER(); if (IN(12)) { pg8::GemmP g{2048, 2048, 32}; pg8::StaticOrder S; S.init(MT / 256, 48, F.G, F.bid, XN, W_CIN, 2048, 2048); EpiCIn E{GU, GVT, SG, GVS, SSQ};
        pg8::gemm_phase<EpiCIn, pg8::StaticOrder>(F.lds + RING_OFF, g, S, E, F.tid); }
    SEAM(12);
    PH_ENTER(); if (IN(13)) c_prep(F, SSQ, args.in[I_CWS], args.in[I_CVG], GVS, WM, out + O_VM);
    SEAM(13);
    PH_ENTER(); if (IN(14)) { pg8::GemmP g{256, 256, 4}; CMixOrder S{F.G, F.bid, (const char*)WM, (const char*)GVT}; EpiCMix E{GU, SG, args.in[I_CVG], args.in[I_CBS]}; pg8::gemm_phase<EpiCMix, CMixOrder>(F.lds + RING_OFF, g, S, E, F.tid); }
    SEAM(14);
    PH_ENTER(); if (IN(15)) { GEMM_RESID(GU, W_COUT, 4096, out + O_YP, out + O_YS);
        DRAIN(15, CC_CHUNKS, cc_run(F, args.in[I_CK] + (size_t)NB * PAST * DM, args.in[I_CV] + (size_t)NB * PAST * DM, KC, VC, c_);); }
    SEAM(15);
    PH_ENTER(); if (IN(16)) norm_rows(F, out + O_YP, out + O_YS, args.in[I_NW] + 3 * DM, XN);
    SEAM(16);
    PH_ENTER(); if (IN(17)) GEMM_AIN(W_AIN[1], 1);
    SEAM(17);
    PH_ENTER(); if (IN(19)) { const float li = 0.8f - 0.6f * expf(-0.3f * 3.f); const float lam = diff_lambda(args.in[I_LQ1] + 64, args.in[I_LK1] + 64, args.in[I_LQ2] + 64, args.in[I_LK2] + 64, li);
        attn_fast(F, Qs, KP, VP, KC, VC, GA, AO_A, lam, 1.f - li, args.in[I_ASG] + 128); }
    SEAM(19);
    PH_ENTER(); if (IN(20)) GEMM_RESID(AO_A, W_AOUT[1], 2048, out + O_YP, out + O_YS);
#undef IN
#undef SEAM
}

extern "C" void kernel_launch(void* const* d_in, const int* in_sizes, int n_in, void* d_out, int out_size, void* d_ws, size_t ws_size, hipStream_t stream) {
    static int grid = 0;
    if (grid == 0) {
        if (n_in != N_IN || (size_t)out_size != O_END || ws_size < WS_END) { fprintf(stderr, "kernel_launch: unexpected shapes: n_in %d out %d ws %zu (need %zu)\n", n_in, out_size, ws_size, (size_t)WS_END); grid = -1; return; }
        int dev = 0, cus = 0;
        if (hipGetDevice(&dev) != hipSuccess || hipDeviceGetAttribute(&cus, hipDeviceAttributeMultiprocessorCount, dev) != hipSuccess) { grid = -1; return; }
        if (hipFuncSetAttribute((const void*)mega, hipFuncAttributeMaxDynamicSharedMemorySize, LDS_BYTES) != hipSuccess) { fprintf(stderr, "kernel_launch: hipFuncSetAttribute failed\n"); grid = -1; return; }
        (void)hipGetLastError();
        grid = cus;
    }
    if (grid < 0) return;
    Args a{};
    for (int i = 0; i < N_IN; ++i) a.in[i] = (const float*)d_in[i];
    a.out = (float*)d_out; a.ws = (unsigned char*)d_ws;
    (void)hipMemsetAsync((char*)d_ws + WS_CTL, 0, CTL_ZERO_BYTES, stream);
    a.ph_lo = 0; a.ph_hi = N_PHASES;
    hipLaunchKernelGGL(mega, dim3(grid), dim3(NTHR), LDS_BYTES, stream, a);
}
```

Baseline: 8.848 ms.

## Fuse RMSNorm into residual GEMM epilogues and fold norm weights into transposed weights

The standalone norm_rows passes between layers are removed. Each residual out-projection epilogue now writes the hidden state as bf16 into a workspace buffer and emits per-row partial sums of squares. The next layer's input GEMM reads that bf16 buffer and scales its accumulators by the reconstructed per-row rstd. The RMSNorm gain is folded into the weight transpose, and the fp32 hidden state is written to the output only at the last layer. The change drops several full-activation read/write passes and phase barriers, at the cost of keeping the residual stream in bf16 between layers (precision risk) and adding extra epilogue work. There are also smaller tweaks: prefetching rope tables, adjusting the attention tile schedule, and zero-padding KT.

```diff
diff --git a/kernel.hip b/kernel.hip
--- a/kernel.hip
+++ b/kernel.hip
@@ -52,17 +52,58 @@
     static constexpr int BMODE = 0;
     const float* base_p; const float* base_s; float* out; int split;
     __device__ __forceinline__ void operator()(const f32x4 (&acc)[2][2][4][2], const Unit& u, int wr, int wc, int fr, int fq) const {
+        { const int l_ = lane_now(); fr = l_ & 15; fq = l_ >> 4; }
         const int col0 = u.pn * BM + wc * 32 + 4 * fq;
 #pragma unroll
-        for (int ai = 0; ai < 2; ++ai)
+        for (int ai = 0; ai < 2; ++ai) {
+            f32x4 bs[4][2][2];
+#pragma unroll
+            for (int m = 0; m < 4; ++m) { const int r = u.pm * BM + ai * HALF + wr * 64 + m * 16 + fr; const float* bp = (r < split) ? base_p + (size_t)r * 2048 : base_s + (size_t)(r - split) * 2048;
+#pragma unroll
+                for (int bj = 0; bj < 2; ++bj)
+#pragma unroll
+                    for (int n = 0; n < 2; ++n) bs[m][bj][n] = *(const f32x4*)(bp + col0 + bj * HALF + n * 16); }
+#pragma unroll
+            for (int m = 0; m < 4; ++m) { const int r = u.pm * BM + ai * HALF + wr * 64 + m * 16 + fr; float* op = out + (size_t)r * 2048;
+#pragma unroll
+                for (int bj = 0; bj < 2; ++bj)
+#pragma unroll
+                    for (int n = 0; n < 2; ++n) *(f32x4*)(op + col0 + bj * HALF + n * 16) = bs[m][bj][n] + acc[ai][bj][m][n]; }
+            asm volatile("" ::: "memory");
+        }
+    }
+};
+
+template <int MODE> struct EpiResidB {
+    static constexpr int BMODE = 1;
+    const float* base_p; const float* base_s; bf16_t* HB; float* out; float* SSQ2;
+    __device__ __forceinline__ void operator()(const f32x4 (&acc)[2][2][4][2], const Unit& u, int wr, int wc, int fr, int fq) const {
+        { const int l_ = lane_now(); fr = l_ & 15; fq = l_ >> 4; }
+        const int col0 = u.pn * BM + wc * 32 + 8 * fq;
+#pragma unroll
+        for (int ai = 0; ai < 2; ++ai) {
+            f32x4 b0[4][2], b1[4][2]; u32x4 hb[4][2];
 #pragma unroll
             for (int m = 0; m < 4; ++m) { const int r = u.pm * BM + ai * HALF + wr * 64 + m * 16 + fr;
-                const float* bp = (r < split) ? base_p + (size_t)r * 2048 : base_s + (size_t)(r - split) * 2048; float* op = out + (size_t)r * 2048;
-#pragma unroll
-                for (int bj = 0; bj < 2; ++bj)
-#pragma unroll
-                    for (int n = 0; n < 2; ++n) { const int c = col0 + bj * HALF + n * 16; const f32x4 bs = *(const f32x4*)(bp + c); *(f32x4*)(op + c) = bs + acc[ai][bj][m][n]; }
-                if (m & 1) asm volatile("" ::: "memory"); }
+#pragma unroll
+                for (int bj = 0; bj < 2; ++bj) {
+                    if (MODE == 0) { const float* bp = ((r < 16384) ? base_p + (size_t)r * 2048 : base_s + (size_t)(r - 16384) * 2048) + col0 + bj * HALF; b0[m][bj] = *(const f32x4*)bp; b1[m][bj] = *(const f32x4*)(bp + 4); }
+                    else hb[m][bj] = *(const u32x4*)(HB + (size_t)r * 2048 + col0 + bj * HALF); } }
+#pragma unroll
+            for (int m = 0; m < 4; ++m) { const int r = u.pm * BM + ai * HALF + wr * 64 + m * 16 + fr; float ss = 0.f;
+#pragma unroll
+                for (int bj = 0; bj < 2; ++bj) { f32x4 h0, h1;
+                    if (MODE == 0) { h0 = b0[m][bj] + acc[ai][bj][m][0]; h1 = b1[m][bj] + acc[ai][bj][m][1]; }
+                    else { const u32x4 w = hb[m][bj];
+                        h0 = (f32x4){__builtin_bit_cast(float, w.x << 16), __builtin_bit_cast(float, w.x & 0xffff0000u), __builtin_bit_cast(float, w.y << 16), __builtin_bit_cast(float, w.y & 0xffff0000u)} + acc[ai][bj][m][0];
+                        h1 = (f32x4){__builtin_bit_cast(float, w.z << 16), __builtin_bit_cast(float, w.z & 0xffff0000u), __builtin_bit_cast(float, w.w << 16), __builtin_bit_cast(float, w.w & 0xffff0000u)} + acc[ai][bj][m][1]; }
+                    if (MODE == 2) { float* op = out + (size_t)r * 2048 + col0 + bj * HALF; *(f32x4*)op = h0; *(f32x4*)(op + 4) = h1; }
+                    else { u32x4 w; w.x = cvt_pk_bf16(h0[0], h0[1]); w.y = cvt_pk_bf16(h0[2], h0[3]); w.z = cvt_pk_bf16(h1[0], h1[1]); w.w = cvt_pk_bf16(h1[2], h1[3]);
+                        *(u32x4*)(HB + (size_t)r * 2048 + col0 + bj * HALF) = w;
+                        ss += (h0[0] * h0[0] + h0[1] * h0[1]) + (h0[2] * h0[2] + h0[3] * h0[3]) + (h1[0] * h1[0] + h1[1] * h1[1]) + (h1[2] * h1[2] + h1[3] * h1[3]); } }
+                if (MODE != 2) { ss += __shfl_xor(ss, 16); ss += __shfl_xor(ss, 32); if (fq == 0) SSQ2[(size_t)r * 32 + u.pn * 4 + wc] = ss; } }
+            asm volatile("" ::: "memory");
+        }
     }
 };
 
@@ -172,7 +213,9 @@
 constexpr size_t MiB = 1u << 20;
 constexpr size_t WS_CTL = 0, CTL_ZERO_BYTES = 1 * MiB;
 constexpr size_t WS_WAIN0 = 8 * MiB, WS_WAOUT0 = 40 * MiB, WS_WRIN = 48 * MiB, WS_WROUT = 96 * MiB, WS_WCIN = 112 * MiB, WS_WCOUT = 160 * MiB, WS_WAIN1 = 176 * MiB, WS_WAOUT1 = 208 * MiB;
-constexpr size_t WS_XN = 216 * MiB, WS_Z = 282 * MiB;
+constexpr size_t WS_SSQ2 = 2 * MiB;
+constexpr size_t WS_HB = 216 * MiB, WS_Z = 282 * MiB;
+constexpr size_t WS_XN0 = 348 * MiB;
 constexpr size_t WS_QS = 546 * MiB, WS_KP = 612 * MiB, WS_VP = 676 * MiB, WS_KC = 740 * MiB, WS_VC = 806 * MiB, WS_AOA = 872 * MiB;
 constexpr size_t WS_KT = 112 * MiB, WS_RG = 282 * MiB, WS_QP = 414 * MiB, WS_KN = 546 * MiB, WS_VS = 612 * MiB, WS_ORET = 900 * MiB;
 constexpr size_t WS_GU = 282 * MiB, WS_SG = 414 * MiB, WS_GVT = 546 * MiB, WS_WM = 678 * MiB, WS_SSQ = 744 * MiB, WS_GVS = 752 * MiB;
@@ -201,6 +244,15 @@
 #pragma unroll
     for (int o = 1; o < 64; o <<= 1) v += __shfl_xor(v, o);
     return v;
+}
+__device__ __forceinline__ void row_rstd(const float* ssq, int pm, int wr, int fr, int fq, float (&rs)[2][4]) {
+#pragma unroll
+    for (int ai = 0; ai < 2; ++ai)
+#pragma unroll
+        for (int m = 0; m < 4; ++m) {
+            if (ssq) { const float* p = ssq + ((size_t)pm * 256 + ai * 128 + wr * 64 + m * 16 + fr) * 32 + 8 * fq; const f32x4 a = *(const f32x4*)p, b = *(const f32x4*)(p + 4);
+                float t = ((a.x + a.y) + (a.z + a.w)) + ((b.x + b.y) + (b.z + b.w)); t += __shfl_xor(t, 16); t += __shfl_xor(t, 32); rs[ai][m] = 1.f / sqrtf(t * (1.f / 2048.f) + EPS); }
+            else rs[ai][m] = 1.f; }
 }
 __device__ __forceinline__ void rope_cs(int pos, int i, int nf, float& c, float& s) {
     const float inv = exp2f(-(float)i / (float)nf * 13.287712379549449f);
@@ -279,10 +331,10 @@
     const float* const* in; float* out; unsigned char* ws;
 };
 
-__device__ __forceinline__ void p0_transpose_item(const float* W, int K, int N, bf16* WT, LAS float* scr, int item, int lane) {
+__device__ __forceinline__ void p0_transpose_item(const float* W, int K, int N, bf16* WT, LAS float* scr, int item, int lane, const float* ksc = nullptr) {
     const int nblk = N / 32, kb = item / nblk, nb = item % nblk, k0 = 64 * kb, n0 = 32 * nb;
 #pragma unroll 8
-    for (int i = 0; i < 32; ++i) { const int kk = 2 * i + (lane >> 5); scr[kk * 33 + (lane & 31)] = W[(size_t)(k0 + kk) * N + n0 + (lane & 31)]; }
+    for (int i = 0; i < 32; ++i) { const int kk = 2 * i + (lane >> 5); const float w_ = W[(size_t)(k0 + kk) * N + n0 + (lane & 31)]; scr[kk * 33 + (lane & 31)] = ksc ? w_ * ksc[k0 + kk] : w_; }
     LDS_WAIT(); asm volatile("" ::: "memory");
     const int c = lane & 7;
 #pragma unroll
@@ -322,10 +374,10 @@
     }
 }
 __device__ __forceinline__ int tw_chunks(int K, int N) { return (K / 64) * (N / 32) / 64; }
-__device__ __forceinline__ void tw_run(Frame& F, const float* W, int K, int N, bf16* WT, int c) {
+__device__ __forceinline__ void tw_run(Frame& F, const float* W, int K, int N, bf16* WT, int c, const float* ksc = nullptr) {
     LAS float* scr = (LAS float*)(F.lds + RING_OFF + F.wave * 16384);
 #pragma unroll 1
-    for (int i = 0; i < 8; ++i) p0_transpose_item(W, K, N, WT, scr, c * 64 + F.wave * 8 + i, F.lane);
+    for (int i = 0; i < 8; ++i) p0_transpose_item(W, K, N, WT, scr, c * 64 + F.wave * 8 + i, F.lane, ksc);
 }
 constexpr int CC_CHUNKS = 2 * (NB * PAST * DM / 4) / 8192;
 __device__ __forceinline__ void cc_run(Frame& F, const float* ck, const float* cv, bf16* KC, bf16* VC, int c) {
@@ -345,10 +397,10 @@
 
 struct EpiAIn {
     static constexpr int BMODE = 2;
-    pg8::bf16_t *Qs, *KP, *VP, *KC, *VC, *GA; float *okp, *ovp, *oks, *ovs; const float* tab; const float* qg; const float* kg;
+    pg8::bf16_t *Qs, *KP, *VP, *KC, *VC, *GA; float *okp, *ovp, *oks, *ovs; const float* tab; const float* qg; const float* kg; const float* ssq;
     __device__ __forceinline__ void operator()(const pg8::f32x4 (&acc)[2][2][4][2], const pg8::Unit& u, int wr, int wc, int fr, int fq) const {
         { const int l_ = lane_now(); fr = l_ & 15; fq = l_ >> 4; }
-        const int pn = u.pn, pm = u.pm, typ = pn >> 3, cl = ((pn & 7) * 4 + wc) * 64 + 8 * fq;
+        const int pn = u.pn, pm = u.pm, typ = pn >> 3, cl = ((pn & 7) * 4 + wc) * 64 + 8 * fq; float rs[2][4]; row_rstd(ssq, pm, wr, fr, fq, rs);
         float g1[8], g2[8];
         if (typ < 2) { const float* gp = (typ == 0 ? qg : kg) + 8 * fq; const pg8::f32x4 a = *(const pg8::f32x4*)gp, b = *(const pg8::f32x4*)(gp + 4), c = *(const pg8::f32x4*)(gp + 32), d = *(const pg8::f32x4*)(gp + 36);
 #pragma unroll
@@ -356,11 +408,19 @@
 #pragma unroll
         for (int ai = 0; ai < 2; ++ai)
 #pragma unroll
-            for (int m = 0; m < 4; ++m) {
+          for (int mp = 0; mp < 2; ++mp) {
+            pg8::f32x4 tq[4][4];
+            if (typ < 2) {
+#pragma unroll
+                for (int m = 2 * mp; m < 2 * mp + 2; ++m) { const int i_ = ai * 128 + wr * 64 + m * 16 + fr; const int pos_ = pm < 64 ? pm * 256 + i_ : PAST + (i_ & 63); const float* tp_ = tab + ((size_t)pos_ * 32 + 8 * fq) * 2;
+#pragma unroll
+                    for (int q4 = 0; q4 < 4; ++q4) tq[m][q4] = *(const pg8::f32x4*)(tp_ + 4 * q4); } }
+#pragma unroll
+            for (int m = 2 * mp; m < 2 * mp + 2; ++m) {
                 const int i = ai * 128 + wr * 64 + m * 16 + fr; const size_t row = (size_t)pm * 256 + i;
                 float x1[8], x2[8];
 #pragma unroll
-                for (int e = 0; e < 4; ++e) { x1[e] = acc[ai][0][m][0][e]; x1[4 + e] = acc[ai][0][m][1][e]; x2[e] = acc[ai][1][m][0][e]; x2[4 + e] = acc[ai][1][m][1][e]; }
+                for (int e = 0; e < 4; ++e) { x1[e] = acc[ai][0][m][0][e] * rs[ai][m]; x1[4 + e] = acc[ai][0][m][1][e] * rs[ai][m]; x2[e] = acc[ai][1][m][0][e] * rs[ai][m]; x2[4 + e] = acc[ai][1][m][1][e] * rs[ai][m]; }
                 size_t drow; pg8::bf16_t* dk; pg8::bf16_t* dv; float* fk; float* fv;
                 if (pm < 64) { drow = row; dk = KP; dv = VP; fk = okp + row * DM; fv = ovp + row * DM; }
                 else { const int s_ = (int)(row - MP); drow = (size_t)(s_ >> 6) * KCROWS + PAST + (s_ & 63); dk = KC; dv = VC; fk = oks + (size_t)s_ * DM; fv = ovs + (size_t)s_ * DM; }
@@ -370,10 +430,9 @@
                     for (int k = 0; k < 8; ++k) ss += x1[k] * x1[k] + x2[k] * x2[k];
                     ss += __shfl_xor(ss, 16); ss += __shfl_xor(ss, 32);
                     const float rstd = 1.f / sqrtf(ss * (1.f / 64.f) + EPS);
-                    const int pos = pm < 64 ? (int)row : PAST + (i & 63);
-                    const float* tp = tab + ((size_t)pos * 32 + 8 * fq) * 2; float o1[8], o2[8];
-#pragma unroll
-                    for (int q4 = 0; q4 < 4; ++q4) { const pg8::f32x4 t = *(const pg8::f32x4*)(tp + 4 * q4);
+                    float o1[8], o2[8];
+#pragma unroll
+                    for (int q4 = 0; q4 < 4; ++q4) { const pg8::f32x4 t = tq[m][q4];
 #pragma unroll
                         for (int z = 0; z < 2; ++z) { const int k = 2 * q4 + z; const float c = t[2 * z], s = t[2 * z + 1], y1 = x1[k] * rstd * g1[k], y2 = x2[k] * rstd * g2[k]; o1[k] = y1 * c - y2 * s; o2[k] = y2 * c + y1 * s; } }
                     if (typ == 0) { v4u w1, w2;
@@ -396,6 +455,7 @@
                 }
                 if (m & 1) asm volatile("" ::: "memory");
             }
+        }
     }
 };
 __device__ __forceinline__ void attn_table(Frame& F, float* tab) {
@@ -561,8 +621,8 @@
     for (int i = 0;; ++i) {
         int qb, h, b = -1;
         if (xcd) { const int x = F.bid & 7, r = F.bid >> 3;
-            if (i < 8) { h = x + 8 * (i >> 2); qb = 127 - ((i & 3) * 32 + ((i & 1) ? 31 - r : r)); }
-            else if (i == 8 && r < 16) { h = x + 8 * (r >> 3); b = r & 7; qb = 0; }
+            if (i < 8) { h = x + 8 * (i >> 2); const int rr = (i == 0) ? (r ^ 8) : r; qb = 127 - ((i & 3) * 32 + ((i & 1) ? 31 - rr : rr)); }
+            else if (i == 8 && (r & 8) == 0) { const int sb = (r & 7) + ((r >> 4) << 3); h = x + 8 * (sb >> 3); b = sb & 7; qb = 0; }
             else break;
         } else { const int idx = i * F.G + ((i & 1) ? F.G - 1 - F.bid : F.bid); if (idx >= NU) break;
             if (idx < 2048) { qb = 127 - (idx >> 4); h = idx & 15; } else { const int j = idx - 2048; b = j >> 4; h = j & 15; qb = 0; } }
@@ -578,10 +638,10 @@
 __device__ __forceinline__ float ret_lg2(int h) { return log2f(1.f - exp2f(-5.f - (float)h)); }
 struct EpiRet {
     static constexpr int BMODE = 0;
-    pg8::bf16_t* QP; pg8::bf16_t* KN; pg8::bf16_t* KT; pg8::bf16_t* VS; pg8::bf16_t* RG; const float* tab;
+    pg8::bf16_t* QP; pg8::bf16_t* KN; pg8::bf16_t* KT; pg8::bf16_t* VS; pg8::bf16_t* RG; const float* tab; const float* ssq;
     __device__ __forceinline__ void operator()(const pg8::f32x4 (&acc)[2][2][4][2], const pg8::Unit& u, int wr, int wc, int fr, int fq) const {
         { const int l_ = lane_now(); fr = l_ & 15; fq = l_ >> 4; }
-        const int pn = u.pn, pm = u.pm;
+        const int pn = u.pn, pm = u.pm; float rs[2][4]; row_rstd(ssq, pm, wr, fr, fq, rs);
 #pragma unroll
         for (int ai = 0; ai < 2; ++ai)
 #pragma unroll
@@ -593,7 +653,7 @@
 #pragma unroll
                     for (int n = 0; n < 2; ++n) { const int c1 = wc * 32 + n * 16 + 4 * fq;
                         const pg8::f32x4 t0 = *(const pg8::f32x4*)(tab + ((size_t)pos * 128 + c1) * 2), t1 = *(const pg8::f32x4*)(tab + ((size_t)pos * 128 + c1) * 2 + 4);
-                        const pg8::f32x4 x1 = acc[ai][0][m][n], x2 = acc[ai][1][m][n];
+                        const pg8::f32x4 x1 = acc[ai][0][m][n] * rs[ai][m], x2 = acc[ai][1][m][n] * rs[ai][m];
                         const float cs[4] = {t0[0], t0[2], t1[0], t1[2]}, sn[4] = {t0[1], t0[3], t1[1], t1[3]}; float o1[4], o2[4];
 #pragma unroll
                         for (int e = 0; e < 4; ++e) { o1[e] = (x1[e] * cs[e] - x2[e] * sn[e]) * sc; o2[e] = (x2[e] * cs[e] + x1[e] * sn[e]) * sc; }
@@ -604,7 +664,7 @@
 #pragma unroll
                             for (int e = 0; e < 4; ++e) { t[(size_t)e * 256] = (pg8::bf16_t)f2bf(o1[e]); t[(size_t)(128 + e) * 256] = (pg8::bf16_t)f2bf(o2[e]); } } }
                 } else if (pn < 32) {
-                    const int h = (pn - 16) >> 1, half = (pn - 16) & 1; const float f = exp2f(-(float)(1 + jj) * ret_lg2(h));
+                    const int h = (pn - 16) >> 1, half = (pn - 16) & 1; const float f = exp2f(-(float)(1 + jj) * ret_lg2(h)) * rs[ai][m];
 #pragma unroll
                     for (int bj = 0; bj < 2; ++bj)
 #pragma unroll
@@ -615,7 +675,7 @@
 #pragma unroll
                     for (int bj = 0; bj < 2; ++bj)
 #pragma unroll
-                        for (int n = 0; n < 2; ++n) { const int c = (pn - 32) * 256 + bj * 128 + wc * 32 + n * 16 + 4 * fq; const pg8::f32x4 x = acc[ai][bj][m][n];
+                        for (int n = 0; n < 2; ++n) { const int c = (pn - 32) * 256 + bj * 128 + wc * 32 + n * 16 + 4 * fq; const pg8::f32x4 x = acc[ai][bj][m][n] * rs[ai][m];
                             v2u w; w.x = pk2(x[0], x[1]); w.y = pk2(x[2], x[3]); *(v2u*)(RG + row * 4096 + c) = w; }
                 }
             }
@@ -735,9 +795,10 @@
         for (int k = 0; k < 8; ++k) so[(size_t)k * 512] = (s0[k] + x[k]) * g64;
     }
 }
-__device__ __forceinline__ void ret_zero_pad(Frame& F, bf16* VS) {
-    const size_t gt = (size_t)F.bid * NTHR + F.tid, NG = (size_t)F.G * NTHR, n = (size_t)NB * 8 * 512 * 24;
+__device__ __forceinline__ void ret_zero_pad(Frame& F, bf16* VS, bf16* KT) {
+    const size_t gt = (size_t)F.bid * NTHR + F.tid, NG = (size_t)F.G * NTHR, n = (size_t)NB * 8 * 512 * 24, n2 = (size_t)NB * 8 * 256 * 24;
     for (size_t i = gt; i < n; i += NG) { const size_t rowi = i / 24, c = i % 24; *(v4u*)(VS + ((size_t)64 * 8 * 512 + rowi) * 512 + 64 + c * 8) = (v4u){0u, 0u, 0u, 0u}; }
+    for (size_t i = gt; i < n2; i += NG) { const size_t rowi = i / 24, c = i % 24; *(v4u*)(KT + ((size_t)64 * 8 * 256 + rowi) * 256 + 64 + c * 8) = (v4u){0u, 0u, 0u, 0u}; }
 }
 __device__ __forceinline__ void ret_table(Frame& F, float* tab) {
     const size_t gt = (size_t)F.bid * NTHR + F.tid, NG = (size_t)F.G * NTHR;
@@ -762,10 +823,10 @@
 }
 struct EpiCIn {
     static constexpr int BMODE = 0;
-    pg8::bf16_t* GU; pg8::bf16_t* GVT; pg8::bf16_t* SG; pg8::bf16_t* GVS; float* SSQ;
+    pg8::bf16_t* GU; pg8::bf16_t* GVT; pg8::bf16_t* SG; pg8::bf16_t* GVS; float* SSQ; const float* ssq;
     __device__ __forceinline__ void operator()(const pg8::f32x4 (&acc)[2][2][4][2], const pg8::Unit& u, int wr, int wc, int fr, int fq) const {
         { const int l_ = lane_now(); fr = l_ & 15; fq = l_ >> 4; }
-        const int pn = u.pn, pm = u.pm, typ = pn >> 4, pt = pn & 15;
+        const int pn = u.pn, pm = u.pm, typ = pn >> 4, pt = pn & 15; float rs[2][4]; row_rstd(ssq, pm, wr, fr, fq, rs);
 #pragma unroll
         for (int ai = 0; ai < 2; ++ai)
 #pragma unroll
@@ -774,7 +835,7 @@
 #pragma unroll
                 for (int bj = 0; bj < 2; ++bj)
 #pragma unroll
-                    for (int n = 0; n < 2; ++n) { const int c = pt * 256 + bj * 128 + wc * 32 + n * 16 + 4 * fq; const pg8::f32x4 x = acc[ai][bj][m][n]; float y[4];
+                    for (int n = 0; n < 2; ++n) { const int c = pt * 256 + bj * 128 + wc * 32 + n * 16 + 4 * fq; const pg8::f32x4 x = acc[ai][bj][m][n] * rs[ai][m]; float y[4];
                         if (typ == 2) {
 #pragma unroll
                             for (int e = 0; e < 4; ++e) y[e] = silu_f(x[e]);
@@ -797,18 +858,22 @@
     LAS float* rs = (LAS float*)(F.lds + RING_OFF);
     const int tid = F.tid;
     for (int it = F.bid; it < 66 * 8; it += F.G) {
-        const int J = it >> 3, g = it & 7; const int cl = J < 64 ? 128 : 64;
+        const int J = it >> 3, g = it & 7;
         __syncthreads();
         if (tid < 256) { const float* p = SSQ + ((size_t)J * 256 + tid) * 64; float s = 0.f;
 #pragma unroll
             for (int k = 0; k < 16; ++k) { const f32x4 x = *(const f32x4*)(p + 4 * k); s += (x.x + x.y) + (x.z + x.w); }
             rs[tid] = 1.f / sqrtf(s * (1.f / 4096.f) + EPS); }
         __syncthreads();
-        bf16* wm = Wm + (size_t)(J * 8 + g) * 65536;
-        for (int e8 = tid; e8 < 8192; e8 += NTHR) { const int i = e8 >> 5, j0 = (e8 & 31) * 8; float y[8];
-#pragma unroll
-            for (int k = 0; k < 8; ++k) { const int j = j0 + k; const bool on = (i / cl == j / cl) && (j % cl <= i % cl);
-                y[k] = on ? wsin[((size_t)g * 128 + (i % cl)) * 128 + (j % cl)] * rs[j] : 0.f; }
+        bf16* wm = Wm + (size_t)(J * 8 + g) * 65536; const int sh = J < 64 ? 7 : 6, cm = (1 << sh) - 1;
+        for (int e8 = tid; e8 < 8192; e8 += NTHR) { const int i = e8 >> 5, j0 = (e8 & 31) * 8, il = i & cm, jl0 = j0 & cm; float y[8];
+            if ((i >> sh) == (j0 >> sh) && jl0 <= il) { const float* wr_ = wsin + ((size_t)g * 128 + il) * 128 + jl0; const f32x4 a = *(const f32x4*)wr_, b = *(const f32x4*)(wr_ + 4);
+                const float wv[8] = {a.x, a.y, a.z, a.w, b.x, b.y, b.z, b.w};
+#pragma unroll
+                for (int k = 0; k < 8; ++k) y[k] = (jl0 + k <= il) ? wv[k] * rs[j0 + k] : 0.f;
+            } else {
+#pragma unroll
+                for (int k = 0; k < 8; ++k) y[k] = 0.f; }
             v4u w; w.x = pk2(y[0], y[1]); w.y = pk2(y[2], y[3]); w.z = pk2(y[4], y[5]); w.w = pk2(y[6], y[7]);
             *(v4u*)(wm + i * 256 + j0) = w; }
     }
@@ -868,7 +933,7 @@
     unsigned char* ws = args.ws; float* out = args.out;
     bf16* W_AIN[2] = {(bf16*)(ws + WS_WAIN0), (bf16*)(ws + WS_WAIN1)}; bf16* W_AOUT[2] = {(bf16*)(ws + WS_WAOUT0), (bf16*)(ws + WS_WAOUT1)};
     bf16* W_RIN = (bf16*)(ws + WS_WRIN); bf16* W_ROUT = (bf16*)(ws + WS_WROUT); bf16* W_CIN = (bf16*)(ws + WS_WCIN); bf16* W_COUT = (bf16*)(ws + WS_WCOUT);
-    bf16* XN = (bf16*)(ws + WS_XN); bf16* Z = (bf16*)(ws + WS_Z);
+    bf16* XN0 = (bf16*)(ws + WS_XN0); bf16* HB = (bf16*)(ws + WS_HB); float* SSQ2 = (float*)(ws + WS_SSQ2);
     bf16* Qs = (bf16*)(ws + WS_QS); bf16* KP = (bf16*)(ws + WS_KP); bf16* VP = (bf16*)(ws + WS_VP); bf16* KC = (bf16*)(ws + WS_KC); bf16* VC = (bf16*)(ws + WS_VC); bf16* AO_A = (bf16*)(ws + WS_AOA);
     bf16* KT = (bf16*)(ws + WS_KT); bf16* RG = (bf16*)(ws + WS_RG); bf16* QP = (bf16*)(ws + WS_QP); bf16* KN = (bf16*)(ws + WS_KN); bf16* VS = (bf16*)(ws + WS_VS); bf16* ORET = (bf16*)(ws + WS_ORET);
     bf16* GU = (bf16*)(ws + WS_GU); bf16* SG = (bf16*)(ws + WS_SG); bf16* GVT = (bf16*)(ws + WS_GVT); bf16* WM = (bf16*)(ws + WS_WM); float* SSQ = (float*)(ws + WS_SSQ); bf16* GVS = (bf16*)(ws + WS_GVS); float* TABR = (float*)(ws + WS_TABR); bf16* KVX = (bf16*)(ws + WS_KVX); float* TABA = (float*)(ws + WS_TABA); bf16* GA = (bf16*)(ws + WS_GA);
@@ -886,31 +951,30 @@
 
 #define GEMM_STORE(Aptr, Wptr, NN, KK, Optr) do { pg8::GemmP g{KK, KK, (KK) / 64}; pg8::StaticOrder S; S.init(MT / 256, (NN) / 256, F.G, F.bid, Aptr, Wptr, KK, KK); pg8::EpiStoreBf16 E{(pg8::bf16_t*)(Optr), NN}; \
         pg8::gemm_phase<pg8::EpiStoreBf16, pg8::StaticOrder>(F.lds + RING_OFF, g, S, E, F.tid); } while (0)
-#define GEMM_RESID(Aptr, Wptr, KK, BP, BS) do { pg8::GemmP g{KK, KK, (KK) / 64}; pg8::StaticOrder S; S.init(MT / 256, DM / 256, F.G, F.bid, Aptr, Wptr, KK, KK); pg8::EpiResid E{BP, BS, out, MP}; \
-        pg8::gemm_phase<pg8::EpiResid, pg8::StaticOrder>(F.lds + RING_OFF, g, S, E, F.tid); } while (0)
+#define GEMM_RESIDB(MODE_, Aptr, Wptr, KK) do { pg8::GemmP g{KK, KK, (KK) / 64}; pg8::StaticOrder S; S.init(MT / 256, DM / 256, F.G, F.bid, Aptr, Wptr, KK, KK); \
+        pg8::EpiResidB<MODE_> E{args.in[I_XP], args.in[I_XS], (pg8::bf16_t*)HB, out, SSQ2}; pg8::gemm_phase<pg8::EpiResidB<MODE_>, pg8::StaticOrder>(F.lds + RING_OFF, g, S, E, F.tid); } while (0)
 
     PH_ENTER(); if (IN(0)) {
         transpose_weight(F, args.in[I_AWIN], 2048, 8192, W_AIN[0]); attn_table(F, TABA);
-        norm_rows(F, args.in[I_XP], args.in[I_XS], args.in[I_NW], XN);
+        norm_rows(F, args.in[I_XP], args.in[I_XS], args.in[I_NW], XN0);
     }
     SEAM(0);
-#define GEMM_AIN(Wptr, J_) do { pg8::GemmP g{2048, 2048, 32}; pg8::StaticOrder S; S.init(MT / 256, 32, F.G, F.bid, XN, Wptr, 2048, 2048); \
-        EpiAIn E{Qs, KP, VP, KC, VC, GA, out + O_KP + (size_t)(J_) * MP * DM, out + O_VP + (size_t)(J_) * MP * DM, out + O_KS + (size_t)(J_) * MS * DM, out + O_VS + (size_t)(J_) * MS * DM, TABA, args.in[I_AQG] + 64 * (J_), args.in[I_AKG] + 64 * (J_)}; \
+#define GEMM_AIN(Aptr, Wptr, J_, SSQP) do { pg8::GemmP g{2048, 2048, 32}; pg8::StaticOrder S; S.init(MT / 256, 32, F.G, F.bid, Aptr, Wptr, 2048, 2048); \
+        EpiAIn E{Qs, KP, VP, KC, VC, GA, out + O_KP + (size_t)(J_) * MP * DM, out + O_VP + (size_t)(J_) * MP * DM, out + O_KS + (size_t)(J_) * MS * DM, out + O_VS + (size_t)(J_) * MS * DM, TABA, args.in[I_AQG] + 64 * (J_), args.in[I_AKG] + 64 * (J_), SSQP}; \
         pg8::gemm_phase<EpiAIn, pg8::StaticOrder>(F.lds + RING_OFF, g, S, E, F.tid); } while (0)
-    PH_ENTER(); if (IN(1)) { GEMM_AIN(W_AIN[0], 0);
+    PH_ENTER(); if (IN(1)) { GEMM_AIN(XN0, W_AIN[0], 0, (const float*)nullptr);
         const int n0 = CC_CHUNKS, n1 = n0 + tw_chunks(2048, 2048), n2 = n1 + TR_CHUNKS;
         DRAIN(1, n2, if (c_ < n0) cc_run(F, args.in[I_CK], args.in[I_CV], KC, VC, c_); else if (c_ < n1) tw_run(F, args.in[I_AWOUT], 2048, 2048, W_AOUT[0], c_ - n0); else tr_run(F, TABR, c_ - n1);); }
     SEAM(1);
     PH_ENTER(); if (IN(3)) { const float li = 0.8f - 0.6f * expf(-0.3f * 0.f); const float lam = diff_lambda(args.in[I_LQ1], args.in[I_LK1], args.in[I_LQ2], args.in[I_LK2], li);
         attn_fast(F, Qs, KP, VP, KC, VC, GA, AO_A, lam, 1.f - li, args.in[I_ASG]); }
     SEAM(3);
-    PH_ENTER(); if (IN(4)) { GEMM_RESID(AO_A, W_AOUT[0], 2048, args.in[I_XP], args.in[I_XS]);
+    PH_ENTER(); if (IN(4)) { GEMM_RESIDB(0, AO_A, W_AOUT[0], 2048);
         const int n0 = tw_chunks(2048, 12288), n1 = n0 + tw_chunks(4096, 2048);
-        DRAIN(4, n1, if (c_ < n0) tw_run(F, args.in[I_RWIN], 2048, 12288, W_RIN, c_); else tw_run(F, args.in[I_RWOUT], 4096, 2048, W_ROUT, c_ - n0);); }
-    SEAM(4);
-    PH_ENTER(); if (IN(5)) { norm_rows(F, out + O_YP, out + O_YS, args.in[I_NW] + DM, XN); ret_zero_pad(F, VS); }
-    SEAM(5);
-    PH_ENTER(); if (IN(6)) { pg8::GemmP g{2048, 2048, 32}; pg8::StaticOrder S; S.init(MT / 256, 48, F.G, F.bid, XN, W_RIN, 2048, 2048); EpiRet E{QP, KN, KT, VS, RG, TABR};
+        DRAIN(4, n1, if (c_ < n0) tw_run(F, args.in[I_RWIN], 2048, 12288, W_RIN, c_, args.in[I_NW] + DM); else tw_run(F, args.in[I_RWOUT], 4096, 2048, W_ROUT, c_ - n0);); }
+    if (IN(4) && IN(6)) xcd_barrier(bar, F.wave == 0 && lane_now() == 0);
+    PH_ENTER(); if (IN(6)) { ret_zero_pad(F, VS, KT);
+        PH_ENTER(); pg8::GemmP g{2048, 2048, 32}; pg8::StaticOrder S; S.init(MT / 256, 48, F.G, F.bid, HB, W_RIN, 2048, 2048); EpiRet E{QP, KN, KT, VS, RG, TABR, SSQ2};
         pg8::gemm_phase<EpiRet, pg8::StaticOrder>(F.lds + RING_OFF, g, S, E, F.tid); }
     SEAM(6);
     PH_ENTER(); if (IN(7)) { { pg8::GemmP g{4096, 2048, 4}; RetQKOrder S{F.G, F.bid, (const char*)QP, (const char*)KN}; EpiRetQK E{QP}; pg8::gemm_phase<EpiRetQK, RetQKOrder>(F.lds + RING_OFF, g, S, E, F.tid); }
@@ -922,31 +986,27 @@
     SEAM(8);
     PH_ENTER(); if (IN(9)) r_out(F, ORET, RG);
     SEAM(9);
-    PH_ENTER(); if (IN(10)) { GEMM_RESID(ORET, W_ROUT, 4096, out + O_YP, out + O_YS);
+    PH_ENTER(); if (IN(10)) { GEMM_RESIDB(1, ORET, W_ROUT, 4096);
         const int n0 = tw_chunks(2048, 12288), n1 = n0 + tw_chunks(4096, 2048), n2 = n1 + tw_chunks(2048, 8192), n3 = n2 + tw_chunks(2048, 2048);
-        DRAIN(10, n3, if (c_ < n0) tw_run(F, args.in[I_CWIN], 2048, 12288, W_CIN, c_); else if (c_ < n1) tw_run(F, args.in[I_CWOUT], 4096, 2048, W_COUT, c_ - n0);
-                      else if (c_ < n2) tw_run(F, args.in[I_AWIN] + (size_t)2048 * 8192, 2048, 8192, W_AIN[1], c_ - n1); else tw_run(F, args.in[I_AWOUT] + (size_t)2048 * 2048, 2048, 2048, W_AOUT[1], c_ - n2);); }
-    SEAM(10);
-    PH_ENTER(); if (IN(11)) norm_rows(F, out + O_YP, out + O_YS, args.in[I_NW] + 2 * DM, XN);
-    SEAM(11);
-    PH_ENTER(); if (IN(12)) { pg8::GemmP g{2048, 2048, 32}; pg8::StaticOrder S; S.init(MT / 256, 48, F.G, F.bid, XN, W_CIN, 2048, 2048); EpiCIn E{GU, GVT, SG, GVS, SSQ};
+        DRAIN(10, n3, if (c_ < n0) tw_run(F, args.in[I_CWIN], 2048, 12288, W_CIN, c_, args.in[I_NW] + 2 * DM); else if (c_ < n1) tw_run(F, args.in[I_CWOUT], 4096, 2048, W_COUT, c_ - n0);
+                      else if (c_ < n2) tw_run(F, args.in[I_AWIN] + (size_t)2048 * 8192, 2048, 8192, W_AIN[1], c_ - n1, args.in[I_NW] + 3 * DM); else tw_run(F, args.in[I_AWOUT] + (size_t)2048 * 2048, 2048, 2048, W_AOUT[1], c_ - n2);); }
+    if (IN(10) && IN(12)) xcd_barrier(bar, F.wave == 0 && lane_now() == 0);
+    PH_ENTER(); if (IN(12)) { pg8::GemmP g{2048, 2048, 32}; pg8::StaticOrder S; S.init(MT / 256, 48, F.G, F.bid, HB, W_CIN, 2048, 2048); EpiCIn E{GU, GVT, SG, GVS, SSQ, SSQ2};
         pg8::gemm_phase<EpiCIn, pg8::StaticOrder>(F.lds + RING_OFF, g, S, E, F.tid); }
     SEAM(12);
     PH_ENTER(); if (IN(13)) c_prep(F, SSQ, args.in[I_CWS], args.in[I_CVG], GVS, WM, out + O_VM);
     SEAM(13);
     PH_ENTER(); if (IN(14)) { pg8::GemmP g{256, 256, 4}; CMixOrder S{F.G, F.bid, (const char*)WM, (const char*)GVT}; EpiCMix E{GU, SG, args.in[I_CVG], args.in[I_CBS]}; pg8::gemm_phase<EpiCMix, CMixOrder>(F.lds + RING_OFF, g, S, E, F.tid); }
     SEAM(14);
-    PH_ENTER(); if (IN(15)) { GEMM_RESID(GU, W_COUT, 4096, out + O_YP, out + O_YS);
+    PH_ENTER(); if (IN(15)) { GEMM_RESIDB(1, GU, W_COUT, 4096);
         DRAIN(15, CC_CHUNKS, cc_run(F, args.in[I_CK] + (size_t)NB * PAST * DM, args.in[I_CV] + (size_t)NB * PAST * DM, KC, VC, c_);); }
-    SEAM(15);
-    PH_ENTER(); if (IN(16)) norm_rows(F, out + O_YP, out + O_YS, args.in[I_NW] + 3 * DM, XN);
-    SEAM(16);
-    PH_ENTER(); if (IN(17)) GEMM_AIN(W_AIN[1], 1);
+    if (IN(15) && IN(17)) xcd_barrier(bar, F.wave == 0 && lane_now() == 0);
+    PH_ENTER(); if (IN(17)) GEMM_AIN(HB, W_AIN[1], 1, (const float*)SSQ2);
     SEAM(17);
     PH_ENTER(); if (IN(19)) { const float li = 0.8f - 0.6f * expf(-0.3f * 3.f); const float lam = diff_lambda(args.in[I_LQ1] + 64, args.in[I_LK1] + 64, args.in[I_LQ2] + 64, args.in[I_LK2] + 64, li);
         attn_fast(F, Qs, KP, VP, KC, VC, GA, AO_A, lam, 1.f - li, args.in[I_ASG] + 128); }
     SEAM(19);
-    PH_ENTER(); if (IN(20)) GEMM_RESID(AO_A, W_AOUT[1], 2048, out + O_YP, out + O_YS);
+    PH_ENTER(); if (IN(20)) GEMM_RESIDB(2, AO_A, W_AOUT[1], 2048);
 #undef IN
 #undef SEAM
 }
```

Measured after the change: 8.674 ms. -2.0%, faster.
